# Performance work log

Measured on AMD Instinct MI355X. Metric: run time of the kernel, lower is better.

The kernel has to match this reference:

```python
"""One inference step of a 4-layer hybrid chunk-causal streaming encoder.

Each layer: RMSNorm -> one combined input projection whose columns are split among three
parallel branches (sliding-window GQA with per-head sinks + ALiBi, short gated depthwise
convolution, 4-head cross-attention into 256 memory tokens). Each branch output is multiplied
by a SiLU gate path, projected to D_MODEL, the three are merged with per-channel sigmoid gates
computed from the normalised input, then one output projection and a residual add. One final RMSNorm.

Inputs:
  x_prompt (BATCH, SEQ, D_MODEL), x_sample (DEC_BATCH, DEC_SEQ, D_MODEL)
  cache_attn_k / cache_attn_v (DEPTH, DEC_BATCH, min(WINDOW, PAST_LEN), N_KV_HEADS, HEAD_DIM)
  cache_conv (DEPTH, DEC_BATCH, CONV_K-1, CONV_W)
  cache_mem_k / cache_mem_v (DEPTH, DEC_BATCH, N_MEM, X_HEADS, X_HEAD_DIM)
  mem_prompt (BATCH, N_MEM, D_MODEL), then the weights.
Returns the tuple:
  y_prompt (BATCH, SEQ, D_MODEL), y_sample (DEC_BATCH, DEC_SEQ, D_MODEL),
  new_attn_k_prompt, new_attn_v_prompt (DEPTH, BATCH, min(WINDOW, SEQ), N_KV_HEADS, HEAD_DIM),
  new_conv_prompt (DEPTH, BATCH, CONV_K-1, CONV_W),
  new_mem_k_prompt, new_mem_v_prompt (DEPTH, BATCH, N_MEM, X_HEADS, X_HEAD_DIM),
  new_attn_k_sample, new_attn_v_sample (DEPTH, DEC_BATCH, DEC_SEQ, N_KV_HEADS, HEAD_DIM),
  new_conv_sample (DEPTH, DEC_BATCH, CONV_K-1, CONV_W)
"""
import jax, jax.numpy as jnp
from jax import lax
import numpy as np


D_MODEL = 1024
BATCH = 2
SEQ = 8192
DEPTH = 4
DEC_BATCH = 8
DEC_SEQ = 32
PAST_LEN = 4096

CHUNK = 64
WINDOW = 128
N_HEADS = 8
N_KV_HEADS = 2
HEAD_DIM = 64
ATT_W = N_HEADS * HEAD_DIM
KV_W = N_KV_HEADS * HEAD_DIM
CONV_W = 512
CONV_K = 3
X_HEADS = 4
X_HEAD_DIM = 128
X_W = X_HEADS * X_HEAD_DIM
N_MEM = 256
N_BRANCH = 3
EPS = 1e-6
SPLIT_SIZES = (ATT_W, KV_W, KV_W, ATT_W, CONV_W, CONV_W, CONV_W, CONV_W, X_W, X_W, N_BRANCH * D_MODEL)
IN_W = sum(SPLIT_SIZES)
SPLIT_POINTS = tuple(int(p) for p in np.cumsum(SPLIT_SIZES)[:-1])


def rmsnorm(x, g):
    x32 = x.astype(jnp.float32)
    y = x32 * lax.rsqrt(jnp.mean(x32 * x32, axis=-1, keepdims=True) + EPS)
    return (y * g.astype(jnp.float32)).astype(x.dtype)


def alibi_slopes(n):
    return jnp.power(2.0, -8.0 * jnp.arange(1, n + 1, dtype=jnp.float32) / n)


def band_attention(q, kb, vb, qpos, kpos, valid, sink):
    B, N, Q, H, D = q.shape
    G = H // N_KV_HEADS
    qg = q.reshape(B, N, Q, N_KV_HEADS, G, D)
    s = jnp.einsum('bnqkgd,bnskd->bnkgqs', qg, kb).astype(jnp.float32) * (D ** -0.5)
    dist = jnp.abs(qpos[:, :, None] - kpos[:, None, :]).astype(jnp.float32)
    slope = alibi_slopes(H).reshape(N_KV_HEADS, G)[None, None, :, :, None, None]
    s = s - slope * dist[None, :, None, None, :, :]
    s = jnp.where(valid[None, :, None, None, None, :], s, -jnp.inf)
    sink_b = sink.astype(jnp.float32).reshape(N_KV_HEADS, G)[None, None, :, :, None, None]
    m = jnp.maximum(jnp.max(s, axis=-1, keepdims=True), sink_b)
    p = jnp.exp(s - m)
    p = p / (jnp.sum(p, axis=-1, keepdims=True) + jnp.exp(sink_b - m))
    o = jnp.einsum('bnkgqs,bnskd->bnqkgd', p.astype(vb.dtype), vb)
    return o.reshape(B, N, Q, H * D)


def prompt_window_attention(q, k, v, sink):
    B, S = q.shape[:2]
    nc = S // CHUNK
    lb = WINDOW // CHUNK
    pad = ((0, 0), (WINDOW, 0), (0, 0), (0, 0))
    kp = jnp.pad(k, pad).reshape(B, nc + lb, CHUNK, N_KV_HEADS, HEAD_DIM)
    vp = jnp.pad(v, pad).reshape(B, nc + lb, CHUNK, N_KV_HEADS, HEAD_DIM)
    kb = jnp.concatenate([kp[:, j:j + nc] for j in range(lb + 1)], axis=2)
    vb = jnp.concatenate([vp[:, j:j + nc] for j in range(lb + 1)], axis=2)
    qb = q.reshape(B, nc, CHUNK, N_HEADS, HEAD_DIM)
    c0 = jnp.arange(nc)[:, None] * CHUNK
    qpos = c0 + jnp.arange(CHUNK)[None, :]
    kpos = c0 - WINDOW + jnp.arange((lb + 1) * CHUNK)[None, :]
    o = band_attention(qb, kb, vb, qpos, kpos, kpos >= 0, sink)
    return o.reshape(B, S, ATT_W)


def sample_window_attention(q, k, v, ck, cv, sink):
    B, T = q.shape[:2]
    W = ck.shape[1]
    kb = jnp.concatenate([ck, k], axis=1)[:, None]
    vb = jnp.concatenate([cv, v], axis=1)[:, None]
    qpos = (PAST_LEN + jnp.arange(T))[None, :]
    kpos = (PAST_LEN - W + jnp.arange(W + T))[None, :]
    valid = jnp.ones((1, W + T), dtype=bool)
    o = band_attention(q[:, None], kb, vb, qpos, kpos, valid, sink)
    return o.reshape(B, T, ATT_W)


def conv3(up, w, b):
    T = up.shape[1] - (CONV_K - 1)
    return sum(up[:, j:j + T] * w[j] for j in range(CONV_K)) + b


def memory_kv(mem, g, wk, wv):
    B, M = mem.shape[:2]
    mn = rmsnorm(mem, g)
    mk = (mn @ wk).reshape(B, M, X_HEADS, X_HEAD_DIM)
    mv = (mn @ wv).reshape(B, M, X_HEADS, X_HEAD_DIM)
    return mk, mv


def cross_attention(q, mk, mv):
    B, T = q.shape[:2]
    s = jnp.einsum('bthd,bmhd->bhtm', q, mk).astype(jnp.float32) * (X_HEAD_DIM ** -0.5)
    p = jax.nn.softmax(s, axis=-1).astype(mv.dtype)
    return jnp.einsum('bhtm,bmhd->bthd', p, mv).reshape(B, T, X_W)


def split_inputs(x, g, w):
    return jnp.split(rmsnorm(x, g) @ w, SPLIT_POINTS, axis=-1)


def merge_branches(attn, ga, conv, bb, gb, xattn, gx, mg, w_pa, w_pb, w_px, w_out):
    ya = (attn * jax.nn.silu(ga)) @ w_pa
    yb = (bb * conv * jax.nn.silu(gb)) @ w_pb
    yx = (xattn * jax.nn.silu(gx)) @ w_px
    sa, sb, sx = jnp.split(jax.nn.sigmoid(mg), N_BRANCH, axis=-1)
    return (sa * ya + sb * yb + sx * yx) @ w_out


def setup_inputs(seed: int = 0) -> dict:
    key = jax.random.key(seed)
    ks = jax.random.split(key, 24)
    f32 = jnp.float32
    win = min(WINDOW, PAST_LEN)
    nrm = lambda k, shape, s: (jax.random.normal(k, shape, f32) * s).astype(f32)
    return {
        'x_prompt': nrm(ks[0], (BATCH, SEQ, D_MODEL), 1.0),
        'x_sample': nrm(ks[1], (DEC_BATCH, DEC_SEQ, D_MODEL), 1.0),
        'cache_attn_k': nrm(ks[2], (DEPTH, DEC_BATCH, win, N_KV_HEADS, HEAD_DIM), 1.0),
        'cache_attn_v': nrm(ks[3], (DEPTH, DEC_BATCH, win, N_KV_HEADS, HEAD_DIM), 1.0),
        'cache_conv': nrm(ks[4], (DEPTH, DEC_BATCH, CONV_K - 1, CONV_W), 1.0),
        'cache_mem_k': nrm(ks[5], (DEPTH, DEC_BATCH, N_MEM, X_HEADS, X_HEAD_DIM), 1.0),
        'cache_mem_v': nrm(ks[6], (DEPTH, DEC_BATCH, N_MEM, X_HEADS, X_HEAD_DIM), 1.0),
        'mem_prompt': nrm(ks[7], (BATCH, N_MEM, D_MODEL), 1.0),
        'norm_g': 1.0 + nrm(ks[8], (DEPTH, D_MODEL), 0.02),
        'w_in': nrm(ks[9], (DEPTH, D_MODEL, IN_W), D_MODEL ** -0.5),
        'attn_sink': nrm(ks[10], (DEPTH, N_HEADS), 0.5),
        'w_pa': nrm(ks[11], (DEPTH, ATT_W, D_MODEL), ATT_W ** -0.5),
        'conv_w': nrm(ks[12], (DEPTH, CONV_K, CONV_W), CONV_K ** -0.5),
        'conv_b': nrm(ks[13], (DEPTH, CONV_W), 0.01),
        'w_pb': nrm(ks[14], (DEPTH, CONV_W, D_MODEL), CONV_W ** -0.5),
        'mem_norm_g': 1.0 + nrm(ks[15], (DEPTH, D_MODEL), 0.02),
        'w_mk': nrm(ks[16], (DEPTH, D_MODEL, X_W), D_MODEL ** -0.5),
        'w_mv': nrm(ks[17], (DEPTH, D_MODEL, X_W), D_MODEL ** -0.5),
        'w_px': nrm(ks[18], (DEPTH, X_W, D_MODEL), X_W ** -0.5),
        'w_out': nrm(ks[19], (DEPTH, D_MODEL, D_MODEL), D_MODEL ** -0.5),
        'final_g': 1.0 + nrm(ks[20], (D_MODEL,), 0.02),
    }


def reference(x_prompt, x_sample, cache_attn_k, cache_attn_v, cache_conv, cache_mem_k, cache_mem_v,
              mem_prompt, norm_g, w_in, attn_sink, w_pa, conv_w, conv_b, w_pb, mem_norm_g,
              w_mk, w_mv, w_px, w_out, final_g):
    xp = x_prompt
    xs = x_sample
    Bp, S = xp.shape[:2]
    Bs, T = xs.shape[:2]
    win_p = min(WINDOW, S)
    pk, pv, pc, pmk, pmv = [], [], [], [], []
    sk, sv, sc = [], [], []
    for l in range(DEPTH):
        q, k, v, ga, bb, cc, hh, gb, xq, gx, mg = split_inputs(xp, norm_g[l], w_in[l])
        q = q.reshape(Bp, S, N_HEADS, HEAD_DIM)
        k = k.reshape(Bp, S, N_KV_HEADS, HEAD_DIM)
        v = v.reshape(Bp, S, N_KV_HEADS, HEAD_DIM)
        attn = prompt_window_attention(q, k, v, attn_sink[l])
        up = jnp.pad(cc * hh, ((0, 0), (CONV_K - 1, 0), (0, 0)))
        conv = conv3(up, conv_w[l], conv_b[l])
        mk, mv = memory_kv(mem_prompt, mem_norm_g[l], w_mk[l], w_mv[l])
        xattn = cross_attention(xq.reshape(Bp, S, X_HEADS, X_HEAD_DIM), mk, mv)
        xp = xp + merge_branches(attn, ga, conv, bb, gb, xattn, gx, mg, w_pa[l], w_pb[l], w_px[l], w_out[l])
        pk.append(k[:, S - win_p:])
        pv.append(v[:, S - win_p:])
        pc.append(up[:, up.shape[1] - (CONV_K - 1):])
        pmk.append(mk)
        pmv.append(mv)
        q, k, v, ga, bb, cc, hh, gb, xq, gx, mg = split_inputs(xs, norm_g[l], w_in[l])
        q = q.reshape(Bs, T, N_HEADS, HEAD_DIM)
        k = k.reshape(Bs, T, N_KV_HEADS, HEAD_DIM)
        v = v.reshape(Bs, T, N_KV_HEADS, HEAD_DIM)
        attn = sample_window_attention(q, k, v, cache_attn_k[l], cache_attn_v[l], attn_sink[l])
        up = jnp.concatenate([cache_conv[l].astype(cc.dtype), cc * hh], axis=1)
        conv = conv3(up, conv_w[l], conv_b[l])
        xattn = cross_attention(xq.reshape(Bs, T, X_HEADS, X_HEAD_DIM), cache_mem_k[l], cache_mem_v[l])
        xs = xs + merge_branches(attn, ga, conv, bb, gb, xattn, gx, mg, w_pa[l], w_pb[l], w_px[l], w_out[l])
        sk.append(k)
        sv.append(v)
        sc.append(up[:, up.shape[1] - (CONV_K - 1):])
    y_prompt = rmsnorm(xp, final_g)
    y_sample = rmsnorm(xs, final_g)
    return (y_prompt, y_sample,
            jnp.stack(pk), jnp.stack(pv), jnp.stack(pc), jnp.stack(pmk), jnp.stack(pmv),
            jnp.stack(sk), jnp.stack(sv), jnp.stack(sc))
```

## Files before the change

kernel.hip:

```cpp
#include <hip/hip_runtime.h>
#include <hip/hip_bf16.h>
#include <cstdio>
#include <cstdint>

#ifndef MK_N_LAUNCHES
#define MK_N_LAUNCHES 1
#endif
#ifndef PROBE_DUP
#define PROBE_DUP 0
#endif

constexpr int DM = 1024, NBATCH = 2, SEQ = 8192, DEPTH = 4, DECB = 8, DECS = 32;
constexpr int MP = NBATCH * SEQ, MS = DECB * DECS, MT = MP + MS;
constexpr int NIN = 7424;
constexpr int NMEM = 256, MEMROWS = NBATCH * NMEM;
constexpr float EPS = 1e-6f;
constexpr float LOG2E = 1.4426950408889634f;
constexpr float QSCALE = 0.125f * LOG2E;

constexpr size_t O_YP = 0, O_YS = 16777216, O_KP = 17039360, O_VP = 17170432, O_CP = 17301504, O_MKP = 17309696, O_MVP = 18358272,
                 O_KS = 19406848, O_VS = 19537920, O_CS = 19668992, O_TOTAL = 19701760;

constexpr size_t MiB = 1u << 20;
constexpr size_t WS_CTL = 0, CTL_ZERO_BYTES = 1 * MiB;
constexpr size_t WS_SS = 256 * 1024;
constexpr size_t WS_WIN = 2 * MiB;
constexpr size_t WS_WP = 60 * MiB;
constexpr size_t WS_WO = 72 * MiB;
constexpr size_t WS_WM = 80 * MiB;
constexpr size_t WS_XB = 88 * MiB;
constexpr size_t WS_MEMB = 121 * MiB;
constexpr size_t WS_RMEM = 122 * MiB;
constexpr size_t WS_CKB = 123 * MiB, WS_CVB = 124 * MiB;
constexpr size_t WS_CMK = 125 * MiB, WS_CMV = 133 * MiB;
constexpr size_t WS_MK = 141 * MiB, WS_MV = 143 * MiB;
constexpr size_t WS_MG = 145 * MiB;
constexpr size_t WS_ABX = 243 * MiB;
constexpr size_t WS_Q = 292 * MiB, WS_GA = 309 * MiB, WS_U = 326 * MiB, WS_WB = 343 * MiB, WS_XQ = 360 * MiB, WS_GX = 377 * MiB;
constexpr size_t WS_K = 394 * MiB, WS_V = 399 * MiB;
constexpr size_t WS_ZF = 292 * MiB;
constexpr size_t WS_ZB = 404 * MiB;
constexpr size_t WS_END = 437 * MiB;
static_assert(WS_SS + 5 * (size_t)MT * 4 <= CTL_ZERO_BYTES, "SS inside memset region");
static_assert(WS_WIN + (size_t)4 * NIN * 1024 * 2 <= WS_WP && WS_XB + (size_t)MT * 1024 * 2 <= WS_MEMB && WS_MG + (size_t)MT * 3072 * 2 <= WS_ABX &&
              WS_ABX + (size_t)MT * 1536 * 2 <= WS_Q && WS_Q + (size_t)MT * 512 * 2 <= WS_GA && WS_K + (size_t)MT * 128 * 2 <= WS_V && WS_V + (size_t)MT * 128 * 2 <= WS_END &&
              WS_ZF + (size_t)MT * 1024 * 4 <= WS_K && WS_ZB + (size_t)MT * 1024 * 2 <= WS_END, "ws map");

typedef unsigned short bf16_t;
typedef short bf16x8 __attribute__((ext_vector_type(8)));
typedef short s16x4 __attribute__((ext_vector_type(4)));
typedef float f32x4 __attribute__((ext_vector_type(4)));
typedef float f32x16 __attribute__((ext_vector_type(16)));
typedef unsigned u32x4 __attribute__((ext_vector_type(4)));
typedef unsigned u32x2 __attribute__((ext_vector_type(2)));
#define LAS __attribute__((address_space(3)))
#define GAS __attribute__((address_space(1)))

__device__ __forceinline__ unsigned cvt_pk_bf16(float lo, float hi) { unsigned r; asm volatile("v_cvt_pk_bf16_f32 %0, %1, %2" : "=v"(r) : "v"(lo), "v"(hi)); return r; }
__device__ __forceinline__ float bf_lo(unsigned w) { return __uint_as_float(w << 16); }
__device__ __forceinline__ float bf_hi(unsigned w) { return __uint_as_float(w & 0xffff0000u); }
__device__ __forceinline__ float sigmoidf_(float x) { return __builtin_amdgcn_rcpf(1.f + __builtin_amdgcn_exp2f(-x * LOG2E)); }
__device__ __forceinline__ float siluf_(float x) { return x * sigmoidf_(x); }
__device__ __forceinline__ void st8(bf16_t* p, f32x4 v0, f32x4 v1) { u32x4 w; w.x = cvt_pk_bf16(v0[0], v0[1]); w.y = cvt_pk_bf16(v0[2], v0[3]); w.z = cvt_pk_bf16(v1[0], v1[1]); w.w = cvt_pk_bf16(v1[2], v1[3]); *(u32x4*)p = w; }

__device__ __forceinline__ void st8_wt(bf16_t* p, f32x4 v0, f32x4 v1) { u32x4 w; w.x = cvt_pk_bf16(v0[0], v0[1]); w.y = cvt_pk_bf16(v0[2], v0[3]); w.z = cvt_pk_bf16(v1[0], v1[1]); w.w = cvt_pk_bf16(v1[2], v1[3]);
    asm volatile("global_store_dwordx4 %0, %1, off sc1\n\ts_nop 1" :: "v"(p), "v"(w) : "memory"); }

namespace pg8 {
constexpr int BM = 256, BK = 64, HALF = 128, HTB = HALF * BK * 2, STAGE_BYTES = 8 * HTB, NXCD = 8, WGM = 8;
__host__ __device__ __forceinline__ int lds_byte(int r, int c) { const int st = (r >> 4) * 2 + (c >> 5), rr = r & 15, cc = c & 31, ob = rr * 64 + cc * 2; return st * 1024 + (ob ^ (((ob >> 9) & 1) << 5)); }
__host__ __device__ __forceinline__ void stage_rc(int b, int& R, int& C) { const int st = b / 1024, sb = b % 1024, swz = sb ^ (((sb >> 9) & 1) << 5); R = (st >> 1) * 16 + swz / 64; C = (st & 1) * 32 + (swz % 64) / 2; }
__host__ __device__ __forceinline__ int perm32(int rho) { const int n = rho >> 4, i = rho & 15; return 8 * (i >> 2) + 4 * n + (i & 3); }

struct Unit { int pm, pn, z; };
struct Gemm { const char* A; const char* B; int lda, ldb, K; long azstep, bzstep; };

struct Sched {
    int nM, nN, nwg, G, c, nz, nextra;
    __device__ void init(int M, int N, int G_, int c_, int nz_, int nextra_) { nM = M / BM; nN = N / BM; nwg = nM * nN; G = G_; c = c_; nz = nz_; nextra = nextra_; }
    __device__ bool next(int i, Unit& u) const {
        const int round = i / nz; u.z = i - round * nz;
        const long L = (long)round * G + c; if (L >= nwg + nextra) return false;
        if (L >= nwg) { const int j = (int)(L - nwg); u.pm = j & 1; u.pn = j >> 1; u.z = 1; return true; }
        int wgid = (int)L; { const int q = nwg / NXCD, r = nwg % NXCD, xcd = wgid % NXCD, off = wgid / NXCD; wgid = (xcd < r ? xcd * (q + 1) : r * (q + 1) + (xcd - r) * q) + off; }
        const int nig = WGM * nN, gid = wgid / nig, fm = gid * WGM, gsz = (nM - fm) < WGM ? (nM - fm) : WGM;
        u.pm = fm + ((wgid % nig) % gsz); u.pn = (wgid % nig) / gsz; return true;
    }
};

struct SchedS {
    int pm, pn0, pnstep, npn, nz;
    __device__ bool next(int i, Unit& u) const { const int round = i / nz; const int pn = pn0 + round * pnstep; if (pn >= npn) return false; u.pm = pm; u.pn = pn; u.z = i - round * nz; return true; }
};

template <class Epi, class SchedT, bool ALIGN_EPI, bool SP2>
__device__ __forceinline__ void gemm_phase(LAS unsigned char* lds, const Gemm g, const SchedT& S, const Epi& E) {
    int tid = threadIdx.x; asm volatile("" : "+v"(tid));
    const int wid = __builtin_amdgcn_readfirstlane(tid >> 6), lane = tid & 63, wr = wid >> 2, wc = wid & 3, fr = lane & 15, fq = lane >> 4;
    const int nt = g.K / BK;
    unsigned voffA[2], voffB[2];
#pragma unroll
    for (int i = 0; i < 2; ++i) { int R, C; stage_rc(tid * 16 + i * 8192, R, C); const int Rb = Epi::PERM ? ((R & ~31) + perm32(R & 31)) : R;
        voffA[i] = (unsigned)(R * g.lda + C) * 2u; voffB[i] = (unsigned)(Rb * g.ldb + C) * 2u; }
    const size_t kstep = (size_t)(BK * 2);
    const size_t hstepA = (size_t)HALF * g.lda * 2, hstepB = (size_t)HALF * g.ldb * 2;
    const size_t tstepA = 2 * hstepA, tstepB = 2 * hstepB;
    const unsigned ldsw = (unsigned)wid * 1024u;
    const int aoff = lds_byte(wr * 64 + fr, fq * 8), boff = lds_byte(wc * 32 + fr, fq * 8);
#define PG8_SA(b, h) (((b) * 2 + (h)) * HTB)
#define PG8_SB(b, h) ((4 + (b) * 2 + (h)) * HTB)
#define PG8_STAGE(bufoff, gbase, voff) do { _Pragma("unroll") for (int _i = 0; _i < 2; ++_i) \
        __builtin_amdgcn_global_load_lds((const unsigned*)((const char*)(gbase) + (voff)[_i]), (LAS unsigned*)(lds + (bufoff) + ldsw + _i * 8192), 16, 0, 0); } while (0)
#define PG8_LDA(dst, b, h) do { _Pragma("unroll") for (int m = 0; m < 4; ++m) _Pragma("unroll") for (int k = 0; k < 2; ++k) dst[m][k] = *(const LAS bf16x8*)(lds + PG8_SA(b, h) + aoff + m * 2048 + k * 1024); } while (0)
#define PG8_LDB(dst, b, h) do { _Pragma("unroll") for (int n = 0; n < 2; ++n) _Pragma("unroll") for (int k = 0; k < 2; ++k) dst[n][k] = *(const LAS bf16x8*)(lds + PG8_SB(b, h) + boff + n * 2048 + k * 1024); } while (0)
#define PG8_MMA(ai, bj, At, Bt) do { __builtin_amdgcn_s_setprio(1); _Pragma("unroll") for (int m = 0; m < 4; ++m) _Pragma("unroll") for (int n = 0; n < 2; ++n) _Pragma("unroll") for (int k = 0; k < 2; ++k) \
        acc[ai][bj][m][n] = __builtin_amdgcn_mfma_f32_16x16x32_bf16(Bt[n][k], At[m][k], acc[ai][bj][m][n], 0, 0, 0); __builtin_amdgcn_s_setprio(0); } while (0)
#define PG8_WAIT_V(n) asm volatile("s_waitcnt vmcnt(" #n ")" ::: "memory")
#define PG8_WAIT_L(n) asm volatile("s_waitcnt lgkmcnt(" #n ")" ::: "memory")
#define PG8_BAR __builtin_amdgcn_s_barrier()
#define PG8_SCHED __builtin_amdgcn_sched_barrier(0)
    Unit cur, nxt; int ui = 0;
    if (!S.next(0, cur)) return;
    f32x4 acc[2][2][4][2];
#pragma unroll
    for (int a = 0; a < 2; ++a)
#pragma unroll
        for (int b = 0; b < 2; ++b)
#pragma unroll
            for (int m = 0; m < 4; ++m)
#pragma unroll
                for (int n = 0; n < 2; ++n) acc[a][b][m][n] = (f32x4){0.f, 0.f, 0.f, 0.f};
    bf16x8 At[4][2], B0[2][2], B1[2][2];
    const char* cA = g.A + (size_t)cur.pm * tstepA + (long)cur.z * g.azstep; const char* cB = g.B + (size_t)cur.pn * tstepB + (long)cur.z * g.bzstep;
    if constexpr (SP2) {
        PG8_STAGE(PG8_SB(0, 0), cB, voffB); PG8_STAGE(PG8_SB(0, 1), cB + hstepB, voffB); PG8_STAGE(PG8_SA(0, 0), cA, voffA); PG8_STAGE(PG8_SA(0, 1), cA + hstepA, voffA);
        if (wr == 1) PG8_BAR;
        PG8_WAIT_V(2); PG8_BAR;
        PG8_STAGE(PG8_SB(1, 0), cB + kstep, voffB); PG8_STAGE(PG8_SA(1, 0), cA + kstep, voffA); PG8_STAGE(PG8_SB(1, 1), cB + hstepB + kstep, voffB);
        PG8_WAIT_V(6); PG8_BAR;
    } else {
        PG8_STAGE(PG8_SB(0, 0), cB, voffB); PG8_STAGE(PG8_SA(0, 0), cA, voffA); PG8_STAGE(PG8_SB(0, 1), cB + hstepB, voffB); PG8_STAGE(PG8_SA(0, 1), cA + hstepA, voffA);
        if (wr == 1) PG8_BAR;
        PG8_WAIT_V(4); PG8_BAR;
        PG8_STAGE(PG8_SB(1, 0), cB + kstep, voffB); PG8_STAGE(PG8_SA(1, 0), cA + kstep, voffA); PG8_STAGE(PG8_SB(1, 1), cB + hstepB + kstep, voffB);
        PG8_WAIT_V(6); PG8_BAR;
    }
    for (;;) {
        const bool has_next = S.next(ui + 1, nxt);
        const char* nA = has_next ? g.A + (size_t)nxt.pm * tstepA + (long)nxt.z * g.azstep : cA; const char* nB = has_next ? g.B + (size_t)nxt.pn * tstepB + (long)nxt.z * g.bzstep : cB;
        for (int t = 0; t < nt; t += 2) {
            const bool last = (t == nt - 2);
            const char* a1 = cA + (size_t)(t + 1) * kstep;
            const char* a2 = last ? nA : cA + (size_t)(t + 2) * kstep; const char* b2 = last ? nB : cB + (size_t)(t + 2) * kstep;
            const char* a3 = a2 + kstep; const char* b3 = b2 + kstep;
            if constexpr (SP2) {
            PG8_LDB(B0, 0, 0); PG8_LDB(B1, 0, 1); PG8_SCHED; PG8_LDA(At, 0, 0); PG8_STAGE(PG8_SA(1, 1), a1 + hstepA, voffA);
            PG8_WAIT_V(8); PG8_WAIT_L(0); PG8_BAR; PG8_MMA(0, 0, At, B0); PG8_MMA(0, 1, At, B1); PG8_BAR; PG8_SCHED;
            PG8_LDA(At, 0, 1); PG8_STAGE(PG8_SB(0, 0), b2, voffB); PG8_STAGE(PG8_SB(0, 1), b2 + hstepB, voffB); PG8_STAGE(PG8_SA(0, 0), a2, voffA);
            PG8_WAIT_V(8); PG8_WAIT_L(0); PG8_BAR; PG8_MMA(1, 0, At, B0); PG8_MMA(1, 1, At, B1); PG8_BAR; PG8_SCHED;
            PG8_LDB(B0, 1, 0); PG8_LDB(B1, 1, 1); PG8_SCHED; PG8_LDA(At, 1, 0); PG8_STAGE(PG8_SA(0, 1), a2 + hstepA, voffA);
            PG8_WAIT_V(8); PG8_WAIT_L(0); PG8_BAR; PG8_MMA(0, 0, At, B0); PG8_MMA(0, 1, At, B1); PG8_BAR; PG8_SCHED;
            PG8_LDA(At, 1, 1); PG8_STAGE(PG8_SB(1, 0), b3, voffB); PG8_STAGE(PG8_SB(1, 1), b3 + hstepB, voffB); PG8_STAGE(PG8_SA(1, 0), a3, voffA);
            PG8_WAIT_V(8); PG8_WAIT_L(0); PG8_BAR; PG8_MMA(1, 0, At, B0); PG8_MMA(1, 1, At, B1); PG8_BAR; PG8_SCHED;
            } else {
            PG8_LDB(B0, 0, 0); PG8_SCHED; PG8_LDA(At, 0, 0); PG8_STAGE(PG8_SA(1, 1), a1 + hstepA, voffA);
            PG8_WAIT_L(8); PG8_BAR; PG8_WAIT_L(0); PG8_MMA(0, 0, At, B0); PG8_BAR; PG8_SCHED;
            PG8_LDB(B1, 0, 1); PG8_STAGE(PG8_SB(0, 0), b2, voffB);
            PG8_BAR; PG8_WAIT_L(0); PG8_MMA(0, 1, At, B1); PG8_BAR;
            PG8_LDA(At, 0, 1); PG8_STAGE(PG8_SA(0, 0), a2, voffA);
            PG8_BAR; PG8_WAIT_L(0); PG8_MMA(1, 0, At, B0); PG8_BAR; PG8_SCHED;
            PG8_STAGE(PG8_SB(0, 1), b2 + hstepB, voffB);
            PG8_WAIT_V(6); PG8_BAR; PG8_MMA(1, 1, At, B1); PG8_BAR;
            PG8_LDB(B0, 1, 0); PG8_SCHED; PG8_LDA(At, 1, 0); PG8_STAGE(PG8_SA(0, 1), a2 + hstepA, voffA);
            PG8_WAIT_L(8); PG8_BAR; PG8_WAIT_L(0); PG8_MMA(0, 0, At, B0); PG8_BAR; PG8_SCHED;
            PG8_LDB(B1, 1, 1); PG8_STAGE(PG8_SB(1, 0), b3, voffB);
            PG8_BAR; PG8_WAIT_L(0); PG8_MMA(0, 1, At, B1); PG8_BAR;
            PG8_LDA(At, 1, 1); PG8_STAGE(PG8_SA(1, 0), a3, voffA);
            PG8_BAR; PG8_WAIT_L(0); PG8_MMA(1, 0, At, B0); PG8_BAR; PG8_SCHED;
            PG8_STAGE(PG8_SB(1, 1), b3 + hstepB, voffB);
            PG8_WAIT_V(6); PG8_BAR; PG8_MMA(1, 1, At, B1); PG8_BAR;
            }
        }
        if constexpr (ALIGN_EPI) { if (wr == 0) PG8_BAR; }
        const bool keep = E(acc, cur, wr, wc, fr, fq);
        if (!has_next) break;
        if (!keep) {
#pragma unroll
        for (int a = 0; a < 2; ++a)
#pragma unroll
            for (int b = 0; b < 2; ++b)
#pragma unroll
                for (int m = 0; m < 4; ++m)
#pragma unroll
                    for (int n = 0; n < 2; ++n) acc[a][b][m][n] = (f32x4){0.f, 0.f, 0.f, 0.f};
        }
        cur = nxt; cA = nA; cB = nB; ++ui;
        if constexpr (ALIGN_EPI) { if (wr == 1) PG8_BAR; }
    }
    PG8_WAIT_V(0);
    if constexpr (!ALIGN_EPI) { if (wr == 0) PG8_BAR; }
    PG8_BAR;
#undef PG8_SA
#undef PG8_SB
#undef PG8_STAGE
#undef PG8_LDA
#undef PG8_LDB
#undef PG8_MMA
#undef PG8_WAIT_V
#undef PG8_WAIT_L
#undef PG8_BAR
#undef PG8_SCHED
}
}

struct EpiIn {
    static constexpr bool PERM = true;
    int layer; const float* ss; const float* rmem;
    bf16_t *Q, *Kb, *Vb, *GA, *U, *WB, *XQ, *GX, *MG, *MK, *MV; float* out;
    __device__ __forceinline__ bool operator()(f32x4 (&acc)[2][2][4][2], const pg8::Unit& u, int wr, int wc, int fr, int fq) const {
        int rowt = wr * 64 + fr, cl = wc * 32 + 8 * fq; asm volatile("" : "+v"(rowt), "+v"(cl));
        if (u.z == 1) {
            const int l = u.pn >> 2, q = u.pn & 3; bf16_t* dst = (q < 2 ? MK : MV) + (size_t)l * 512 * 512 + (q & 1) * 256 + cl; float* fo = out + (q < 2 ? O_MKP : O_MVP) + (size_t)l * 512 * 512 + (q & 1) * 256 + cl;
#pragma unroll
            for (int ai = 0; ai < 2; ++ai)
#pragma unroll
                for (int m = 0; m < 4; ++m) { const int row = u.pm * 256 + ai * 128 + rowt + m * 16; const float rs = rmem[row];
#pragma unroll
                    for (int bj = 0; bj < 2; ++bj) { const f32x4 v0 = acc[ai][bj][m][0] * rs, v1 = acc[ai][bj][m][1] * rs;
                        st8(dst + (size_t)row * 512 + bj * 128, v0, v1); *(f32x4*)(fo + (size_t)row * 512 + bj * 128) = v0; *(f32x4*)(fo + (size_t)row * 512 + bj * 128 + 4) = v1; }
                    asm volatile("" ::: "memory"); }
            return false;
        }
        const int pn = u.pn;
        bf16_t* o0; bf16_t* o1; int ld = 512, mode = 0; float sc = 1.f;
        if (pn < 2) { o0 = Q + pn * 256 + cl; o1 = o0 + 128; sc = QSCALE; }
        else if (pn == 2) { o0 = Kb + cl; o1 = Vb + cl; ld = 128; }
        else if (pn < 5) { o0 = GA + (pn - 3) * 256 + cl; o1 = o0 + 128; mode = 1; }
        else if (pn < 9) { o0 = U + (pn - 5) * 128 + cl; o1 = o0; mode = 3; }
        else if (pn < 13) { o0 = WB + (pn - 9) * 128 + cl; o1 = o0; mode = 4; }
        else if (pn < 15) { o0 = XQ + (pn - 13) * 256 + cl; o1 = o0 + 128; }
        else if (pn < 17) { o0 = GX + (pn - 15) * 256 + cl; o1 = o0 + 128; mode = 1; }
        else { o0 = MG + (pn - 17) * 256 + cl; o1 = o0 + 128; ld = 3072; mode = 2; }
        const float* ssr = ss + (size_t)u.pm * 256 + rowt;
#pragma unroll
        for (int ai = 0; ai < 2; ++ai)
#pragma unroll
            for (int m = 0; m < 4; ++m) {
                const int rt = ai * 128 + rowt + m * 16; const size_t roff = ((size_t)u.pm * 256 + rt) * ld; const float rs = rsqrtf(ssr[ai * 128 + m * 16] * (1.0f / 1024.0f) + EPS) * sc;
                f32x4 a00 = acc[ai][0][m][0] * rs, a01 = acc[ai][0][m][1] * rs, a10 = acc[ai][1][m][0] * rs, a11 = acc[ai][1][m][1] * rs;
                if (mode >= 3) {
                    if (mode == 3) { a00 = a00 * a10; a01 = a01 * a11; }
                    else {
#pragma unroll
                        for (int e = 0; e < 4; ++e) { a00[e] = a00[e] * siluf_(a10[e]); a01[e] = a01[e] * siluf_(a11[e]); } }
                    st8(o0 + roff, a00, a01);
                } else {
                    if (mode == 1) {
#pragma unroll
                        for (int e = 0; e < 4; ++e) { a00[e] = siluf_(a00[e]); a01[e] = siluf_(a01[e]); a10[e] = siluf_(a10[e]); a11[e] = siluf_(a11[e]); } }
                    else if (mode == 2) {
#pragma unroll
                        for (int e = 0; e < 4; ++e) { a00[e] = sigmoidf_(a00[e]); a01[e] = sigmoidf_(a01[e]); a10[e] = sigmoidf_(a10[e]); a11[e] = sigmoidf_(a11[e]); } }
                    st8(o0 + roff, a00, a01); st8(o1 + roff, a10, a11);
                }
                asm volatile("" ::: "memory");
            }
        const bool lastp = (u.pm == 31 || u.pm == 63), samp = (u.pm == 64);
        if ((pn == 2 || (pn >= 5 && pn < 9)) && (lastp || samp)) {
            const int bp = u.pm == 63 ? 1 : 0;
#pragma unroll
            for (int ai = 0; ai < 2; ++ai)
#pragma unroll
                for (int m = 0; m < 4; ++m) {
                    const int rt = ai * 128 + rowt + m * 16; const float rs = rsqrtf(ssr[ai * 128 + m * 16] * (1.0f / 1024.0f) + EPS);
                    const f32x4 a00 = acc[ai][0][m][0] * rs, a01 = acc[ai][0][m][1] * rs, a10 = acc[ai][1][m][0] * rs, a11 = acc[ai][1][m][1] * rs;
                    if (pn == 2) {
                        if (samp) { const size_t o = ((size_t)layer * 256 + rt) * 128 + cl; *(f32x4*)(out + O_KS + o) = a00; *(f32x4*)(out + O_KS + o + 4) = a01; *(f32x4*)(out + O_VS + o) = a10; *(f32x4*)(out + O_VS + o + 4) = a11; }
                        else if (ai == 1) { const size_t o = ((size_t)(layer * 2 + bp) * 128 + (rt - 128)) * 128 + cl;
                            *(f32x4*)(out + O_KP + o) = a00; *(f32x4*)(out + O_KP + o + 4) = a01; *(f32x4*)(out + O_VP + o) = a10; *(f32x4*)(out + O_VP + o + 4) = a11; }
                    } else {
                        const int ch = (pn - 5) * 128 + cl; const f32x4 u0 = a00 * a10, u1 = a01 * a11;
                        if (samp) { const int t = rt & 31, b = rt >> 5; if (t >= 30) { float* p = out + O_CS + ((size_t)(layer * 8 + b) * 2 + (t - 30)) * 512 + ch; *(f32x4*)p = u0; *(f32x4*)(p + 4) = u1; } }
                        else if (rt >= 254) { float* p = out + O_CP + ((size_t)(layer * 2 + bp) * 2 + (rt - 254)) * 512 + ch; *(f32x4*)p = u0; *(f32x4*)(p + 4) = u1; }
                    }
                    asm volatile("" ::: "memory");
                }
        }
        return false;
    }
};

struct EpiBranch {
    static constexpr bool PERM = true;
    const bf16_t* MG; bf16_t* ZB;
    __device__ __forceinline__ bool operator()(f32x4 (&acc)[2][2][4][2], const pg8::Unit& u, int wr, int wc, int fr, int fq) const {
        int rowt = wr * 64 + fr, cl = wc * 32 + 8 * fq; asm volatile("" : "+v"(rowt), "+v"(cl));
        const bf16_t* gp = MG + ((size_t)u.pm * 256 + rowt) * 3072 + u.z * 1024 + u.pn * 256 + cl;
        if (u.z < 2) {
#pragma unroll
            for (int ai = 0; ai < 2; ++ai)
#pragma unroll
                for (int m = 0; m < 4; ++m) {
#pragma unroll
                    for (int bj = 0; bj < 2; ++bj) { const bf16_t* g = gp + (size_t)(ai * 128 + m * 16) * 3072 + bj * 128;
                        const u32x4 ga = *(const u32x4*)g, gb = *(const u32x4*)(g + 1024);
#define RAT(x, y) ((x) * __builtin_amdgcn_rcpf(__builtin_fmaxf((y), 1e-30f)))
                        f32x4& v0 = acc[ai][bj][m][0]; f32x4& v1 = acc[ai][bj][m][1];
                        v0[0] *= RAT(bf_lo(ga.x), bf_lo(gb.x)); v0[1] *= RAT(bf_hi(ga.x), bf_hi(gb.x)); v0[2] *= RAT(bf_lo(ga.y), bf_lo(gb.y)); v0[3] *= RAT(bf_hi(ga.y), bf_hi(gb.y));
                        v1[0] *= RAT(bf_lo(ga.z), bf_lo(gb.z)); v1[1] *= RAT(bf_hi(ga.z), bf_hi(gb.z)); v1[2] *= RAT(bf_lo(ga.w), bf_lo(gb.w)); v1[3] *= RAT(bf_hi(ga.w), bf_hi(gb.w));
#undef RAT
                    }
                    asm volatile("" ::: "memory"); }
            return true;
        }
        bf16_t* zp = ZB + ((size_t)u.pm * 256 + rowt) * 1024 + u.pn * 256 + cl;
#pragma unroll
        for (int ai = 0; ai < 2; ++ai)
#pragma unroll
            for (int m = 0; m < 4; ++m) {
#pragma unroll
                for (int bj = 0; bj < 2; ++bj) { const u32x4 gw = *(const u32x4*)(gp + (size_t)(ai * 128 + m * 16) * 3072 + bj * 128);
                    f32x4 v0 = acc[ai][bj][m][0], v1 = acc[ai][bj][m][1];
                    v0[0] *= bf_lo(gw.x); v0[1] *= bf_hi(gw.x); v0[2] *= bf_lo(gw.y); v0[3] *= bf_hi(gw.y);
                    v1[0] *= bf_lo(gw.z); v1[1] *= bf_hi(gw.z); v1[2] *= bf_lo(gw.w); v1[3] *= bf_hi(gw.w);
                    st8(zp + (size_t)(ai * 128 + m * 16) * 1024 + bj * 128, v0, v1); }
                asm volatile("" ::: "memory"); }
        return false;
    }
};

struct EpiOut {
    static constexpr bool PERM = true;
    const float* xold_p; const float* xold_s; float* xnew; const bf16_t* XB; bf16_t* XBo; float* ssn;
    __device__ __forceinline__ bool operator()(f32x4 (&acc)[2][2][4][2], const pg8::Unit& u, int wr, int wc, int fr, int fq) const {
        int rowt = wr * 64 + fr, cl = wc * 32 + 8 * fq; asm volatile("" : "+v"(rowt), "+v"(cl));
#pragma unroll
        for (int ai = 0; ai < 2; ++ai)
#pragma unroll
            for (int m = 0; m < 4; ++m) { const size_t row = (size_t)u.pm * 256 + ai * 128 + rowt + m * 16; float sq = 0.f;
#pragma unroll
                for (int bj = 0; bj < 2; ++bj) { const int col = u.pn * 256 + bj * 128 + cl; f32x4 x0, x1;
                    if (xold_p) { const float* src = (row < (size_t)MP) ? xold_p + row * 1024 : xold_s + (row - MP) * 1024; x0 = *(const f32x4*)(src + col); x1 = *(const f32x4*)(src + col + 4); }
                    else { const u32x4 w = *(const u32x4*)(XB + row * 1024 + col); x0 = (f32x4){bf_lo(w.x), bf_hi(w.x), bf_lo(w.y), bf_hi(w.y)}; x1 = (f32x4){bf_lo(w.z), bf_hi(w.z), bf_lo(w.w), bf_hi(w.w)}; }
                    x0 += acc[ai][bj][m][0]; x1 += acc[ai][bj][m][1];
                    if (xnew) { *(f32x4*)(xnew + row * 1024 + col) = x0; *(f32x4*)(xnew + row * 1024 + col + 4) = x1; }
                    st8(XBo + row * 1024 + col, x0, x1);
                    sq += (x0[0] * x0[0] + x0[1] * x0[1]) + (x0[2] * x0[2] + x0[3] * x0[3]) + (x1[0] * x1[0] + x1[1] * x1[1]) + (x1[2] * x1[2] + x1[3] * x1[3]); }
                sq += __shfl_xor(sq, 16); sq += __shfl_xor(sq, 32);
                if (fq == 0) atomicAdd(ssn + row, sq); }
        return false;
    }
};

namespace wattn {
constexpr int SLOT = 8192;
constexpr int L_K = 0, L_V = 3 * SLOT, L_WS = 6 * SLOT, L_OST = L_WS + 8 * 256, L_END = L_OST + 8 * 4096;
__device__ __forceinline__ int crow(int r, int hi) { return (r & 3) + 8 * (r >> 2) + 4 * hi; }
struct Ptrs { const bf16_t *Q, *KB, *VB, *CKB, *CVB, *GA; bf16_t* ABX; const float* sink; };

__device__ __forceinline__ void pv(f32x16* o, int vb, bf16x8 pa0, bf16x8 pa1, bf16x8 pa2, bf16x8 pa3) {
#pragma unroll
    for (int d0 = 0; d0 < 2; ++d0) { s16x4 lo[4], hi[4];
#pragma unroll
        for (int ks = 0; ks < 4; ++ks) {
            asm volatile("ds_read_b64_tr_b16 %0,%1 offset:%c2" : "=&v"(lo[ks]) : "v"(vb), "i"(d0 * 4096 + ks * 1024) : "memory");
            asm volatile("ds_read_b64_tr_b16 %0,%1 offset:%c2" : "=&v"(hi[ks]) : "v"(vb), "i"(d0 * 4096 + ks * 1024 + 512) : "memory"); }
        asm volatile("s_waitcnt lgkmcnt(0)" ::: "memory"); __builtin_amdgcn_sched_barrier(0);
#define WPK(k) (bf16x8){lo[k][0], lo[k][1], lo[k][2], lo[k][3], hi[k][0], hi[k][1], hi[k][2], hi[k][3]}
        o[d0] = __builtin_amdgcn_mfma_f32_32x32x16_bf16(pa0, WPK(0), o[d0], 0, 0, 0);
        o[d0] = __builtin_amdgcn_mfma_f32_32x32x16_bf16(pa1, WPK(1), o[d0], 0, 0, 0);
        o[d0] = __builtin_amdgcn_mfma_f32_32x32x16_bf16(pa2, WPK(2), o[d0], 0, 0, 0);
        o[d0] = __builtin_amdgcn_mfma_f32_32x32x16_bf16(pa3, WPK(3), o[d0], 0, 0, 0);
#undef WPK
    }
}

__device__ __forceinline__ void unit(char* shm, const Ptrs& P, int layer, bool sample, int b, int c, int g) {
    int tid = threadIdx.x; asm volatile("" : "+v"(tid));
    const int lane = tid & 63, r32 = lane & 31, hi = lane >> 5; const int wid = __builtin_amdgcn_readfirstlane(tid >> 6);
    const int qrow0 = sample ? MP + 32 * b : b * SEQ + 64 * c;
    const int t0 = sample ? 0 : (c >= 2 ? 0 : 2 - c);
#pragma unroll
    for (int t = 0; t < 3; ++t) {
        if (t >= t0) {
            const bf16_t *kb, *vb; int clampr;
            if (sample && t < 2) { const size_t off = ((size_t)(layer * 8 + b) * 128 + 64 * t) * 128; kb = P.CKB + off; vb = P.CVB + off; clampr = 63; }
            else { const size_t row = sample ? (size_t)qrow0 : (size_t)(qrow0 - 128 + 64 * t); kb = P.KB + row * 128; vb = P.VB + row * 128; clampr = sample ? 31 : 63; }
            const int key = lane < clampr ? lane : clampr;
            const u32x4 kv = *(const u32x4*)(kb + (size_t)key * 128 + g * 64 + wid * 8);
            int vkey = 16 * (wid & 3) + (lane >> 2); vkey = vkey < clampr ? vkey : clampr; const int vd = (wid >> 2) * 32 + (lane & 3) * 8;
            const u32x4 vv = *(const u32x4*)(vb + (size_t)vkey * 128 + g * 64 + vd);
            *(u32x4*)(shm + L_K + t * SLOT + tid * 16) = kv;
            *(u32x4*)(shm + L_V + t * SLOT + tid * 16) = vv;
        }
    }
    __syncthreads();
    const int nrb = sample ? 1 : 2;
    if (wid < 4 * nrb) {
        const int j = sample ? wid : (wid >> 1), rb = sample ? 0 : (wid & 1);
        const int head = 4 * g + j, qi = rb * 32 + r32;
        const bf16_t* qp = P.Q + (size_t)(qrow0 + qi) * 512 + head * 64 + hi * 8;
        bf16x8 qr[4];
#pragma unroll
        for (int d0 = 0; d0 < 4; ++d0) qr[d0] = *(const bf16x8*)(qp + d0 * 16);
        f32x16 p[3][2];
#pragma unroll
        for (int t = 0; t < 3; ++t) {
            if (t >= t0) {
#pragma unroll
                for (int blk = 0; blk < 2; ++blk) { f32x16 a = {};
#pragma unroll
                    for (int d0 = 0; d0 < 4; ++d0) { const bf16x8 kf = *(const bf16x8*)(shm + L_K + t * SLOT + (2 * d0 + hi) * 1024 + (blk * 32 + r32) * 16);
                        a = __builtin_amdgcn_mfma_f32_32x32x16_bf16(kf, qr[d0], a, 0, 0, 0); }
                    p[t][blk] = a; }
            } else {
#pragma unroll
                for (int blk = 0; blk < 2; ++blk)
#pragma unroll
                    for (int r = 0; r < 16; ++r) p[t][blk][r] = -1e30f;
            }
        }
        const float slope2 = __builtin_amdgcn_exp2f(-(float)(head + 1)) * LOG2E;
        const float sink2 = P.sink[layer * 8 + head] * LOG2E;
        float basef = (float)(qi + 128 - 4 * hi); asm volatile("" : "+v"(basef));
        float mx = sink2;
#pragma unroll
        for (int t = 0; t < 3; ++t)
#pragma unroll
            for (int blk = 0; blk < 2; ++blk)
#pragma unroll
                for (int r = 0; r < 16; ++r) {
                    const float kc = (float)(64 * t + 32 * blk + (r & 3) + 8 * (r >> 2));
                    float s = p[t][blk][r] - slope2 * __builtin_fabsf(basef - kc);
                    if (sample && t == 2 && blk == 1) s = -1e30f;
                    if (t < t0) s = -1e30f;
                    p[t][blk][r] = s; mx = __builtin_fmaxf(mx, s);
                }
        { auto rr = __builtin_amdgcn_permlane32_swap(__float_as_uint(mx), __float_as_uint(mx), false, false); mx = __builtin_fmaxf(__uint_as_float(rr[0]), __uint_as_float(rr[1])); }
        float sum = 0.f;
#pragma unroll
        for (int t = 0; t < 3; ++t)
#pragma unroll
            for (int blk = 0; blk < 2; ++blk)
#pragma unroll
                for (int r = 0; r < 16; ++r) { const float e = __builtin_amdgcn_exp2f(p[t][blk][r] - mx); p[t][blk][r] = e; sum += e; }
        { auto rr = __builtin_amdgcn_permlane32_swap(__float_as_uint(sum), __float_as_uint(sum), false, false); sum = __uint_as_float(rr[0]) + __uint_as_float(rr[1]); }
        const float l = sum + __builtin_amdgcn_exp2f(sink2 - mx);
        f32x16 o[2]; o[0] = f32x16{}; o[1] = f32x16{};
        const int vb0 = (int)(unsigned)(uintptr_t)(shm + L_V) + ((lane >> 4) & 1) * 32 + (lane & 3) * 8 + (4 * hi + ((lane & 15) >> 2)) * 64;
#pragma unroll
        for (int t = 0; t < 3; ++t) {
            if (t >= t0) {
                u32x4 w0, w1, w2, w3;
#define PKW(P_, B_) cvt_pk_bf16(P_[B_], P_[B_ + 1])
                w0 = (u32x4){PKW(p[t][0], 0), PKW(p[t][0], 2), PKW(p[t][0], 4), PKW(p[t][0], 6)};
                w1 = (u32x4){PKW(p[t][0], 8), PKW(p[t][0], 10), PKW(p[t][0], 12), PKW(p[t][0], 14)};
                w2 = (u32x4){PKW(p[t][1], 0), PKW(p[t][1], 2), PKW(p[t][1], 4), PKW(p[t][1], 6)};
                w3 = (u32x4){PKW(p[t][1], 8), PKW(p[t][1], 10), PKW(p[t][1], 12), PKW(p[t][1], 14)};
#undef PKW
                pv(o, vb0 + t * SLOT, __builtin_bit_cast(bf16x8, w0), __builtin_bit_cast(bf16x8, w1), __builtin_bit_cast(bf16x8, w2), __builtin_bit_cast(bf16x8, w3));
            }
        }
        float* wsf = (float*)(shm + L_WS) + wid * 64;
        if (hi == 0) wsf[r32] = l;
        asm volatile("s_waitcnt lgkmcnt(0)" ::: "memory");
        bf16_t* stg = (bf16_t*)(shm + L_OST) + wid * 2048;
#pragma unroll
        for (int r = 0; r < 16; ++r) { const int orow = crow(r, hi); const float rl = __builtin_amdgcn_rcpf(wsf[orow]);
#pragma unroll
            for (int d0 = 0; d0 < 2; ++d0) { const float v = o[d0][r] * rl; stg[orow * 64 + d0 * 32 + r32] = (bf16_t)(cvt_pk_bf16(v, v) & 0xffffu); } }
        asm volatile("s_waitcnt lgkmcnt(0)" ::: "memory");
#pragma unroll
        for (int i = 0; i < 4; ++i) { const int row = i * 8 + (lane >> 3), ch = lane & 7;
            const u32x4 ov = *(const u32x4*)(stg + row * 64 + ch * 8);
            const size_t grow = (size_t)(qrow0 + rb * 32 + row);
            const u32x4 gv = *(const u32x4*)(P.GA + grow * 512 + head * 64 + ch * 8);
            u32x4 w;
            w.x = cvt_pk_bf16(bf_lo(ov.x) * bf_lo(gv.x), bf_hi(ov.x) * bf_hi(gv.x)); w.y = cvt_pk_bf16(bf_lo(ov.y) * bf_lo(gv.y), bf_hi(ov.y) * bf_hi(gv.y));
            w.z = cvt_pk_bf16(bf_lo(ov.z) * bf_lo(gv.z), bf_hi(ov.z) * bf_hi(gv.z)); w.w = cvt_pk_bf16(bf_lo(ov.w) * bf_lo(gv.w), bf_hi(ov.w) * bf_hi(gv.w));
            *(u32x4*)(P.ABX + grow * 1536 + head * 64 + ch * 8) = w; }
    }
    __syncthreads();
}
}

namespace xattn {
constexpr int D = 128, NW = 8, QBLK = 32, KVBLK = 64;
constexpr float SCALE = 0.088388347648318440f;
constexpr float THR = 0.f;
constexpr int LDQ = 512, LDK = 512;
constexpr size_t SHM_V = KVBLK * D * 2, SHM_K = KVBLK * D * 2, SHM_ATTN = 2 * SHM_V + 2 * SHM_K + NW * 64 * 4;
constexpr int L_OST2 = (int)SHM_ATTN;
#define KSWZ(row, colB) ((row) * 256 + ((colB) ^ (((row) & 7) << 4)))
#define SBAR() __builtin_amdgcn_sched_barrier(0)
__device__ __forceinline__ int crow(int r, int hi) { return (r & 3) + 8 * (r >> 2) + 4 * hi; }
__device__ __forceinline__ void partialSM(f32x16& p0, f32x16& p1, float& m_reg, float& mn, float& alpha) {
    constexpr float C = SCALE * 1.4426950408889634f;
    float pmax = p0[0];
#pragma unroll
    for (int r = 1; r < 16; ++r) pmax = fmaxf(pmax, p0[r]);
#pragma unroll
    for (int r = 0; r < 16; ++r) pmax = fmaxf(pmax, p1[r]);
    { auto rr = __builtin_amdgcn_permlane32_swap(__float_as_uint(pmax), __float_as_uint(pmax), false, false); pmax = fmaxf(__uint_as_float(rr[0]), __uint_as_float(rr[1])); }
    if (__builtin_expect(__all(pmax - m_reg <= THR / SCALE), 1)) { mn = m_reg; alpha = 1.f; }
    else { mn = fmaxf(m_reg, pmax); alpha = __builtin_amdgcn_exp2f((m_reg - mn) * C); m_reg = mn; }
    const float mnC = -mn * C;
#pragma unroll
    for (int r = 0; r < 16; ++r) p0[r] = fmaf(p0[r], C, mnC);
#pragma unroll
    for (int r = 0; r < 16; ++r) p1[r] = fmaf(p1[r], C, mnC);
#pragma unroll
    for (int r = 0; r < 16; ++r) p0[r] = __builtin_amdgcn_exp2f(p0[r]);
}
__device__ __forceinline__ void finishSM(f32x16& p0, f32x16& p1, float alpha, float& l_reg, bf16x8& pa0, bf16x8& pa1, bf16x8& pa2, bf16x8& pa3) {
#pragma unroll
    for (int r = 0; r < 16; ++r) p1[r] = __builtin_amdgcn_exp2f(p1[r]);
    float ps = 0;
#pragma unroll
    for (int r = 0; r < 16; ++r) ps += p0[r];
#pragma unroll
    for (int r = 0; r < 16; ++r) ps += p1[r];
    { auto rr = __builtin_amdgcn_permlane32_swap(__float_as_uint(ps), __float_as_uint(ps), false, false); ps = __uint_as_float(rr[0]) + __uint_as_float(rr[1]); }
    l_reg = l_reg * alpha + ps;
#define PK4(P, BASE, OUT) do { unsigned a0 = cvt_pk_bf16(P[BASE + 0], P[BASE + 1]), a1 = cvt_pk_bf16(P[BASE + 2], P[BASE + 3]);   \
    unsigned b0 = cvt_pk_bf16(P[BASE + 4], P[BASE + 5]), b1 = cvt_pk_bf16(P[BASE + 6], P[BASE + 7]);                              \
    auto r0 = __builtin_amdgcn_permlane32_swap(a0, b0, false, false); auto r1 = __builtin_amdgcn_permlane32_swap(a1, b1, false, false); \
    u32x4 w = {r0[0], r1[0], r0[1], r1[1]}; OUT = __builtin_bit_cast(bf16x8, w); } while (0)
    PK4(p0, 0, pa0); PK4(p0, 8, pa1); PK4(p1, 0, pa2); PK4(p1, 8, pa3);
#undef PK4
}
__device__ __forceinline__ void qkt(f32x16& p0, f32x16& p1, const char* Ks, const bf16x8* qr, int r32, int hi) {
    p0 = f32x16{}; p1 = f32x16{};
#pragma unroll
    for (int d0 = 0; d0 < 8; ++d0) { const int cb = (d0 * 16 + hi * 8) * 2;
        const bf16x8 b0 = *reinterpret_cast<const bf16x8*>(Ks + KSWZ(r32, cb));
        const bf16x8 b1 = *reinterpret_cast<const bf16x8*>(Ks + KSWZ(32 + r32, cb));
        p0 = __builtin_amdgcn_mfma_f32_32x32x16_bf16(b0, qr[d0], p0, 0, 0, 0);
        p1 = __builtin_amdgcn_mfma_f32_32x32x16_bf16(b1, qr[d0], p1, 0, 0, 0); }
}
__device__ __forceinline__ int v_st(int k, int c) { const int kk = (k & ~0xC) | ((k & 4) << 1) | ((k & 8) >> 1); return ((kk >> 3) * 4 + (c >> 5)) * 512 + ((kk & 7) * 32 + (c & 31)) * 2; }
__device__ __forceinline__ int v_rd_base(int lane) { return ((lane & 3) << 3) | (((lane >> 2) & 3) << 6) | (((lane >> 4) & 1) << 5) | (((lane >> 5) & 1) << 8); }
constexpr int v_rd_off(int d0, int ks, int half) { return d0 * 512 + ks * 4096 + half * 2048; }
template <int OFF> __device__ __forceinline__ s16x4 tr_read(int vb) { s16x4 r; asm volatile("ds_read_b64_tr_b16 %0, %1 offset:%2" : "=&v"(r) : "v"(vb), "i"(OFF) : "memory"); return r; }
template <int D0> __device__ __forceinline__ void pv_one(f32x16& od, int vb, bf16x8 pa0, bf16x8 pa1, bf16x8 pa2, bf16x8 pa3) {
    const s16x4 l0 = tr_read<v_rd_off(D0, 0, 0)>(vb), h0 = tr_read<v_rd_off(D0, 0, 1)>(vb), l1 = tr_read<v_rd_off(D0, 1, 0)>(vb), h1 = tr_read<v_rd_off(D0, 1, 1)>(vb);
    const s16x4 l2 = tr_read<v_rd_off(D0, 2, 0)>(vb), h2 = tr_read<v_rd_off(D0, 2, 1)>(vb), l3 = tr_read<v_rd_off(D0, 3, 0)>(vb), h3 = tr_read<v_rd_off(D0, 3, 1)>(vb);
    asm volatile("s_waitcnt lgkmcnt(0)" ::: "memory"); SBAR();
#define XPK(L, H) (bf16x8){L[0], L[1], L[2], L[3], H[0], H[1], H[2], H[3]}
    od = __builtin_amdgcn_mfma_f32_32x32x16_bf16(pa0, XPK(l0, h0), od, 0, 0, 0);
    od = __builtin_amdgcn_mfma_f32_32x32x16_bf16(pa1, XPK(l1, h1), od, 0, 0, 0);
    od = __builtin_amdgcn_mfma_f32_32x32x16_bf16(pa2, XPK(l2, h2), od, 0, 0, 0);
    od = __builtin_amdgcn_mfma_f32_32x32x16_bf16(pa3, XPK(l3, h3), od, 0, 0, 0);
#undef XPK
}
__device__ __forceinline__ void pv_d0(f32x16* o, int vb, bf16x8 pa0, bf16x8 pa1, bf16x8 pa2, bf16x8 pa3) {
    pv_one<0>(o[0], vb, pa0, pa1, pa2, pa3); pv_one<1>(o[1], vb, pa0, pa1, pa2, pa3); pv_one<2>(o[2], vb, pa0, pa1, pa2, pa3); pv_one<3>(o[3], vb, pa0, pa1, pa2, pa3);
}
__device__ __forceinline__ void body(const bf16_t* __restrict__ Qb, const bf16_t* __restrict__ Kh, const bf16_t* __restrict__ Vh, const bf16_t* __restrict__ Gb, bf16_t* __restrict__ Ob, int nvw, char* lds) {
    constexpr int seq = 256;
    int tid = threadIdx.x; asm volatile("" : "+v"(tid));
    const int wid = __builtin_amdgcn_readfirstlane(tid >> 6), lane = tid & 63, r32 = lane & 31, hi = lane >> 5;
    const int widq = wid < nvw ? wid : 0;
    char* V_lds = lds; char* K_lds = lds + 2 * SHM_V;
    float* ws = (float*)(lds + 2 * SHM_V + 2 * SHM_K) + wid * 64; float* li_l = ws; float* al_l = ws + 32;
    float m_reg = -1e30f, l_reg = 0; f32x16 o[4] = {}; bf16x8 qr[8];
    const bf16_t* Qw = Qb + (long)(widq * QBLK + r32) * LDQ + hi * 8;
#pragma unroll
    for (int d0 = 0; d0 < 8; ++d0) qr[d0] = *reinterpret_cast<const bf16x8*>(Qw + d0 * 16);
    const int sr = tid >> 4, sc = (tid & 15) * 8, vst0 = v_st(sr, sc), vst1 = v_st(32 + sr, sc);
    const int vb0 = (int)(unsigned)(uintptr_t)V_lds + v_rd_base(lane);
    struct { bf16x8 vs0, vs1, ks0, ks1; } sr_[2];
#define SLOAD(i, k0) do { sr_[i].vs0 = *reinterpret_cast<const bf16x8*>(&Vh[(long)((k0) + sr) * LDK + sc]); sr_[i].vs1 = *reinterpret_cast<const bf16x8*>(&Vh[(long)((k0) + 32 + sr) * LDK + sc]); \
    sr_[i].ks0 = *reinterpret_cast<const bf16x8*>(&Kh[(long)((k0) + sr) * LDK + sc]); sr_[i].ks1 = *reinterpret_cast<const bf16x8*>(&Kh[(long)((k0) + 32 + sr) * LDK + sc]); } while (0)
#define SWRITE(b, i) do { *(bf16x8*)(V_lds + (b) * SHM_V + vst0) = sr_[i].vs0;          \
    *(bf16x8*)(V_lds + (b) * SHM_V + vst1) = sr_[i].vs1; const int kc = sc * 2;               \
    *(bf16x8*)(K_lds + (b) * SHM_K + KSWZ(sr, kc)) = sr_[i].ks0;                       \
    *(bf16x8*)(K_lds + (b) * SHM_K + KSWZ(32 + sr, kc)) = sr_[i].ks1; } while (0)
#define SWAIT() asm volatile("s_waitcnt vmcnt(4)" ::: "memory")
#define RESC(a) do { if (__any((a) < 1.f)) { if (hi == 0) al_l[r32] = (a); asm volatile("s_waitcnt lgkmcnt(0)" ::: "memory"); \
    _Pragma("unroll") for (int d = 0; d < 4; ++d) _Pragma("unroll") for (int r = 0; r < 16; ++r) o[d][r] *= al_l[crow(r, hi)]; } } while (0)
    f32x16 pA0, pA1, pB0, pB1; float mnA, mnB, alA, alB; bf16x8 pa0, pa1, pa2, pa3; constexpr int NT = seq / KVBLK;
    constexpr int SE = 0, SO = 1;
    SLOAD(SE, 0); asm volatile("s_waitcnt vmcnt(0)" ::: "memory"); SWRITE(0, SE); __syncthreads();
    qkt(pA0, pA1, K_lds, qr, r32, hi); partialSM(pA0, pA1, m_reg, mnA, alA);
    SLOAD(SO, KVBLK); if (2 < NT) SLOAD(SE, 2 * KVBLK);
    SWAIT(); SWRITE(1, SO); __syncthreads();
#pragma unroll 1
    for (int j = 1; j + 1 < NT; j += 2) {
        SBAR(); qkt(pB0, pB1, K_lds + SHM_K, qr, r32, hi);
        finishSM(pA0, pA1, alA, l_reg, pa0, pa1, pa2, pa3); SBAR();
        SLOAD(SO, (j + 2) * KVBLK); SBAR();
        pv_d0(o, vb0, pa0, pa1, pa2, pa3); partialSM(pB0, pB1, m_reg, mnB, alB);
        __syncthreads(); SWAIT(); SWRITE(0, SE);
        RESC(alB); __syncthreads();
        SBAR(); qkt(pA0, pA1, K_lds, qr, r32, hi);
        finishSM(pB0, pB1, alB, l_reg, pa0, pa1, pa2, pa3); SBAR();
        if (j + 3 < NT) SLOAD(SE, (j + 3) * KVBLK); SBAR();
        pv_d0(o, vb0 + (int)SHM_V, pa0, pa1, pa2, pa3); partialSM(pA0, pA1, m_reg, mnA, alA);
        __syncthreads(); SWAIT(); SWRITE(1, SO);
        RESC(alA); __syncthreads();
    }
    SBAR(); qkt(pB0, pB1, K_lds + SHM_K, qr, r32, hi);
    finishSM(pA0, pA1, alA, l_reg, pa0, pa1, pa2, pa3); SBAR();
    pv_d0(o, vb0, pa0, pa1, pa2, pa3); partialSM(pB0, pB1, m_reg, mnB, alB);
    __syncthreads(); RESC(alB);
    finishSM(pB0, pB1, alB, l_reg, pa0, pa1, pa2, pa3); SBAR();
    pv_d0(o, vb0 + (int)SHM_V, pa0, pa1, pa2, pa3);
    if (hi == 0) li_l[r32] = l_reg; asm volatile("s_waitcnt lgkmcnt(0)" ::: "memory");
    bf16_t* stg = (bf16_t*)(wid < 4 ? K_lds + wid * 8192 : lds + L_OST2 + (wid - 4) * 8192);
#pragma unroll
    for (int r = 0; r < 16; ++r) { const int orow = crow(r, hi); const float rl = __builtin_amdgcn_rcpf(li_l[orow]);
#pragma unroll
        for (int d0 = 0; d0 < 4; ++d0) { const float v = o[d0][r] * rl; stg[orow * 128 + d0 * 32 + r32] = (bf16_t)(cvt_pk_bf16(v, v) & 0xffffu); } }
    asm volatile("s_waitcnt lgkmcnt(0)" ::: "memory");
    if (wid < nvw) {
#pragma unroll
        for (int i = 0; i < 8; ++i) { const int row = i * 4 + (lane >> 4), ch = lane & 15;
            const u32x4 ov = *(const u32x4*)(stg + row * 128 + ch * 8);
            const long grow = (long)(wid * QBLK + row);
            const u32x4 gv = *(const u32x4*)(Gb + grow * 512 + ch * 8);
            u32x4 w;
            w.x = cvt_pk_bf16(bf_lo(ov.x) * bf_lo(gv.x), bf_hi(ov.x) * bf_hi(gv.x)); w.y = cvt_pk_bf16(bf_lo(ov.y) * bf_lo(gv.y), bf_hi(ov.y) * bf_hi(gv.y));
            w.z = cvt_pk_bf16(bf_lo(ov.z) * bf_lo(gv.z), bf_hi(ov.z) * bf_hi(gv.z)); w.w = cvt_pk_bf16(bf_lo(ov.w) * bf_lo(gv.w), bf_hi(ov.w) * bf_hi(gv.w));
            *(u32x4*)(Ob + grow * 1536 + ch * 8) = w; }
    }
    __syncthreads();
#undef SLOAD
#undef SWRITE
#undef SWAIT
#undef RESC
}
#undef KSWZ
#undef SBAR
}

typedef GAS unsigned gu32;
#define RLX_AGENT __ATOMIC_RELAXED, __HIP_MEMORY_SCOPE_AGENT
#define XB_TMO      128
#define XB_XCNT(j)  (256  + 64 * (j))
#define XB_XSUB(j)  (1280 + 64 * (j))
#define XB_XGEN(j)  (2304 + 64 * (j))
#define XB_TOP      3328
#define XB_TOPGEN   3392
#define XCD_BAR_WORDS 3456
#define XB_SPIN_CAP (1u << 18)
__device__ __forceinline__ unsigned xb_ld(unsigned* p)              { return __hip_atomic_load(p, __ATOMIC_RELAXED, __HIP_MEMORY_SCOPE_AGENT); }
__device__ __forceinline__ unsigned xb_add(unsigned* p, unsigned v) { return __hip_atomic_fetch_add(p, v, __ATOMIC_RELAXED, __HIP_MEMORY_SCOPE_AGENT); }
__device__ __forceinline__ unsigned xb_xcc_id() { return (unsigned)__builtin_amdgcn_s_getreg((3 << 11) | 20) & 0xFu; }
#define XB_SPIN(cond, bar) do { unsigned _sp = 0; while (cond) { __builtin_amdgcn_s_sleep(1); \
    if ((++_sp & 255u) == 0u) { if (xb_ld(&(bar)[XB_TMO])) break; if (_sp > XB_SPIN_CAP) { atomicAdd(&(bar)[XB_TMO], 1u); break; } } } } while (0)
struct XcdBarrier { unsigned* bar; unsigned x; volatile LAS unsigned* st; };
__device__ __forceinline__ XcdBarrier xcd_barrier_post(unsigned* bar, volatile LAS unsigned* st) {
    XcdBarrier b; b.bar = bar; b.x = xb_xcc_id(); b.st = st;
    if (threadIdx.x == 0) (void)xb_add(&bar[XB_XCNT(b.x)], 1u);
    return b;
}
__device__ __forceinline__ void xcd_barrier_complete(unsigned* bar, unsigned x, unsigned& nloc, unsigned& nx) {
    const unsigned G = gridDim.x * gridDim.y * gridDim.z;
    unsigned sum, cnt, mine, sp = 0u;
    for (;;) {
        sum = 0u; cnt = 0u; mine = 0u;
#pragma unroll
        for (unsigned j = 0; j < 16; ++j) { const unsigned c = xb_ld(&bar[XB_XCNT(j)]); sum += c; cnt += (c > 0u) ? 1u : 0u; mine = (j == x) ? c : mine; }
        if (sum == G) break;
        __builtin_amdgcn_s_sleep(1);
        if ((++sp & 255u) == 0u) { if (xb_ld(&bar[XB_TMO])) break; if (sp > XB_SPIN_CAP) { atomicAdd(&bar[XB_TMO], 1u); break; } }
    }
    nloc = mine > 0u ? mine : 1u; nx = cnt > 0u ? cnt : 1u;
}
__device__ __forceinline__ void xcd_barrier(const XcdBarrier& b) {
    asm volatile("s_waitcnt vmcnt(0)" ::: "memory");
    __syncthreads();
    if (threadIdx.x == 0) {
        unsigned* bar = b.bar;
        __builtin_amdgcn_s_waitcnt(0);
        unsigned nloc = b.st[0], nx = b.st[1];
        if (nloc == 0u) { xcd_barrier_complete(bar, b.x, nloc, nx); b.st[0] = nloc; b.st[1] = nx; }
        const unsigned old = xb_add(&bar[XB_XSUB(b.x)], 1u);
        const unsigned gen = old / nloc;
        if (old + 1u == (gen + 1u) * nloc) {
            __builtin_amdgcn_fence(__ATOMIC_RELEASE, "agent");
            asm volatile("s_waitcnt vmcnt(0)" ::: "memory");
            const unsigned og = xb_add(&bar[XB_TOP], 1u);
            const unsigned tg = og / nx;
            if (og + 1u == (tg + 1u) * nx) xb_add(&bar[XB_TOPGEN], 1u);
            else XB_SPIN(xb_ld(&bar[XB_TOPGEN]) == tg, bar);
            __builtin_amdgcn_fence(__ATOMIC_ACQUIRE, "agent");
            xb_add(&bar[XB_XGEN(b.x)], 1u);
            asm volatile("s_waitcnt vmcnt(0)" ::: "memory");
        } else {
            XB_SPIN(xb_ld(&bar[XB_XGEN(b.x)]) == gen, bar);
            __builtin_amdgcn_fence(__ATOMIC_ACQUIRE, "agent");
            asm volatile("s_waitcnt vmcnt(0)" ::: "memory");
        }
    }
    __syncthreads();
}

__device__ __forceinline__ void s_barrier_n(unsigned* cnt, unsigned target, unsigned* tmo) {
    asm volatile("s_waitcnt vmcnt(0)" ::: "memory");
    __syncthreads();
    if (threadIdx.x == 0) {
        __builtin_amdgcn_fence(__ATOMIC_RELEASE, "agent");
        asm volatile("s_waitcnt vmcnt(0)" ::: "memory");
        (void)xb_add(cnt, 1u);
        unsigned sp = 0;
        while (xb_ld(cnt) < target) { __builtin_amdgcn_s_sleep(1); if (++sp > (1u << 22)) { atomicAdd(tmo, 1u); break; } }
        __builtin_amdgcn_fence(__ATOMIC_ACQUIRE, "agent");
        asm volatile("s_waitcnt vmcnt(0)" ::: "memory");
    }
    __syncthreads();
}

constexpr int NWAVES = 8;
constexpr int N_PHASES = 2 + 4 * DEPTH;
constexpr int CW_BAR = 4096;
constexpr int CW_SBAR = 8192;
constexpr int NS = 8;
constexpr int RING_BYTES = 131072, LDSCTL_OFF = RING_BYTES, MISC_OFF = LDSCTL_OFF + 320, LDS_BYTES = 147456;
static_assert(wattn::L_END <= RING_BYTES && xattn::L_OST2 + 4 * 8192 <= RING_BYTES, "phase scratch inside the ring");

struct Args { const void* in[21]; float* out; unsigned char* ws; int ph_lo, ph_hi; };

__device__ __forceinline__ float wave_sum(float v) {
#pragma unroll
    for (int o = 1; o < 64; o <<= 1) v += __shfl_xor(v, o);
    return v;
}
__device__ __forceinline__ void tr_item64(const float* W, int ldw, int k0, int ncol0, const float* gk, bf16_t* WT, int ldd, int drow0, int dcol0, int lane) {
    const int n4 = lane & 15, kq = lane >> 4;
    const float* src = W + (size_t)(k0 + 16 * kq) * ldw + ncol0 + 4 * n4;
    f32x4 v[16];
#pragma unroll
    for (int i = 0; i < 16; ++i) v[i] = *(const f32x4*)(src + (size_t)i * ldw);
    if (gk) { const f32x4* gp = (const f32x4*)(gk + k0 + 16 * kq);
#pragma unroll
        for (int q = 0; q < 4; ++q) { const f32x4 gq = gp[q];
#pragma unroll
            for (int e = 0; e < 4; ++e) v[4 * q + e] = v[4 * q + e] * gq[e]; } }
    bf16_t* d = WT + (size_t)(drow0 + 4 * n4) * ldd + dcol0 + k0 + 16 * kq;
#pragma unroll
    for (int j = 0; j < 4; ++j) {
        u32x4 lo, hi;
        lo.x = cvt_pk_bf16(v[0][j], v[1][j]); lo.y = cvt_pk_bf16(v[2][j], v[3][j]); lo.z = cvt_pk_bf16(v[4][j], v[5][j]); lo.w = cvt_pk_bf16(v[6][j], v[7][j]);
        hi.x = cvt_pk_bf16(v[8][j], v[9][j]); hi.y = cvt_pk_bf16(v[10][j], v[11][j]); hi.z = cvt_pk_bf16(v[12][j], v[13][j]); hi.w = cvt_pk_bf16(v[14][j], v[15][j]);
        *(u32x4*)(d + (size_t)j * ldd) = lo; *(u32x4*)(d + (size_t)j * ldd + 8) = hi; }
}
__device__ __forceinline__ int in_srcmap(int n) {
    if (n < 1280) return n;
    if (n < 2304) { const int i = (n - 1280) >> 8, w = (n - 1280) & 255; return w < 128 ? 1792 + 128 * i + w : 2304 + 128 * i + (w - 128); }
    if (n < 3328) { const int i = (n - 2304) >> 8, w = (n - 2304) & 255; return w < 128 ? 1280 + 128 * i + w : 2816 + 128 * i + (w - 128); }
    return n;
}
__device__ __forceinline__ float row_to_bf16(const float* xrow, bf16_t* orow, int lane) {
    const f32x4* xr = (const f32x4*)xrow + lane; f32x4 v[4]; float s = 0.f;
#pragma unroll
    for (int j = 0; j < 4; ++j) { v[j] = xr[64 * j]; s += (v[j][0] * v[j][0] + v[j][1] * v[j][1]) + (v[j][2] * v[j][2] + v[j][3] * v[j][3]); }
    u32x2* o8 = (u32x2*)orow + lane;
#pragma unroll
    for (int j = 0; j < 4; ++j) { u32x2 w; w.x = cvt_pk_bf16(v[j][0], v[j][1]); w.y = cvt_pk_bf16(v[j][2], v[j][3]); o8[64 * j] = w; }
    return wave_sum(s);
}

__global__ void __launch_bounds__(NWAVES * 64, 2) fwd_kernel(Args args) {
    extern __shared__ __attribute__((aligned(16))) unsigned char lds[];
    LAS unsigned char* ldsl = (LAS unsigned char*)lds;
    volatile LAS unsigned* MISC = (volatile LAS unsigned*)(ldsl + MISC_OFF);
    const int tid = threadIdx.x, lane = tid & 63, wave = __builtin_amdgcn_readfirstlane(tid >> 6);
    const int G = gridDim.x; const int bx = blockIdx.x; const int vcu = (G % 8 == 0) ? (bx % 8) * (G / 8) + bx / 8 : bx;
    unsigned char* ws = args.ws; float* out = args.out;
    unsigned* ctl = (unsigned*)(ws + WS_CTL);
    for (int u = tid; u < (LDS_BYTES - LDSCTL_OFF) / 4; u += NWAVES * 64) ((LAS unsigned*)(ldsl + LDSCTL_OFF))[u] = 0u;
    __syncthreads();
    XcdBarrier bar = xcd_barrier_post(ctl + CW_BAR, MISC + 8);
    const int lo = args.ph_lo, hi = args.ph_hi;
#define IN(k) (lo <= (k) && (k) < hi)
#define SEAM(k) do { if (IN(k) && IN((k) + 1)) { xcd_barrier(bar); if (PROBE_DUP & 32) xcd_barrier(bar); } } while (0)

    const float* x_prompt = (const float*)args.in[0]; const float* x_sample = (const float*)args.in[1];
    const float* cache_attn_k = (const float*)args.in[2]; const float* cache_attn_v = (const float*)args.in[3]; const float* cache_conv = (const float*)args.in[4];
    const float* cache_mem_k = (const float*)args.in[5]; const float* cache_mem_v = (const float*)args.in[6]; const float* mem_prompt = (const float*)args.in[7];
    const float* norm_g = (const float*)args.in[8]; const float* w_in = (const float*)args.in[9]; const float* attn_sink = (const float*)args.in[10];
    const float* w_pa = (const float*)args.in[11]; const float* conv_w = (const float*)args.in[12]; const float* conv_b = (const float*)args.in[13];
    const float* w_pb = (const float*)args.in[14]; const float* mem_norm_g = (const float*)args.in[15]; const float* w_mk = (const float*)args.in[16];
    const float* w_mv = (const float*)args.in[17]; const float* w_px = (const float*)args.in[18]; const float* w_out = (const float*)args.in[19]; const float* final_g = (const float*)args.in[20];

    float* SS = (float*)(ws + WS_SS);
    bf16_t* WIN = (bf16_t*)(ws + WS_WIN); bf16_t* WP = (bf16_t*)(ws + WS_WP); bf16_t* WO = (bf16_t*)(ws + WS_WO); bf16_t* WM = (bf16_t*)(ws + WS_WM);
    bf16_t* XB = (bf16_t*)(ws + WS_XB); bf16_t* MEMB = (bf16_t*)(ws + WS_MEMB); float* RMEM = (float*)(ws + WS_RMEM);
    bf16_t* CKB = (bf16_t*)(ws + WS_CKB); bf16_t* CVB = (bf16_t*)(ws + WS_CVB); bf16_t* CMK = (bf16_t*)(ws + WS_CMK); bf16_t* CMV = (bf16_t*)(ws + WS_CMV);
    bf16_t* MK = (bf16_t*)(ws + WS_MK); bf16_t* MV = (bf16_t*)(ws + WS_MV); bf16_t* MG = (bf16_t*)(ws + WS_MG); bf16_t* ABX = (bf16_t*)(ws + WS_ABX);
    bf16_t* Qb = (bf16_t*)(ws + WS_Q); bf16_t* GA = (bf16_t*)(ws + WS_GA); bf16_t* Ub = (bf16_t*)(ws + WS_U); bf16_t* WBb = (bf16_t*)(ws + WS_WB);
    bf16_t* XQ = (bf16_t*)(ws + WS_XQ); bf16_t* GX = (bf16_t*)(ws + WS_GX); bf16_t* Kb = (bf16_t*)(ws + WS_K); bf16_t* Vb = (bf16_t*)(ws + WS_V);
    float* ZF = (float*)(ws + WS_ZF); bf16_t* ZB = (bf16_t*)(ws + WS_ZB);
    const int gw = vcu * NWAVES + wave, NGW = G * NWAVES;

#ifndef NO_P0
    for (int rep_ = 0; rep_ < ((PROBE_DUP & 16) ? 2 : 1); ++rep_)
    if (IN(0)) {
        constexpr int I_IN = 16 * 116, I_P = 3 * 8 * 16, I_O = 16 * 16, I_M = 2 * 16 * 8, I_L = I_IN + I_P + I_O + I_M;
        for (int it = gw; it < DEPTH * I_L; it += NGW) {
            const int l = it / I_L; int r = it - l * I_L;
            if (r < I_IN) { const int kb = r / 116, nb = r - kb * 116; tr_item64(w_in + (size_t)l * 1024 * NIN, NIN, 64 * kb, in_srcmap(64 * nb), norm_g + l * 1024, WIN + (size_t)l * NIN * 1024, 1024, 64 * nb, 0, lane); continue; }
            r -= I_IN;
            if (r < I_P) { const int br = r / 128, q = r - br * 128, kb = q >> 4, nb = q & 15; const float* W = (br == 0 ? w_pa : br == 1 ? w_pb : w_px) + (size_t)l * 512 * 1024;
                tr_item64(W, 1024, 64 * kb, 64 * nb, nullptr, WP + (size_t)l * 1024 * 1536, 1536, 64 * nb, br * 512, lane); continue; }
            r -= I_P;
            if (r < I_O) { const int kb = r >> 4, nb = r & 15; tr_item64(w_out + (size_t)l * 1024 * 1024, 1024, 64 * kb, 64 * nb, nullptr, WO + (size_t)l * 1024 * 1024, 1024, 64 * nb, 0, lane); continue; }
            r -= I_O;
            { const int kv = r >> 7, q = r & 127, kb = q >> 3, nb = q & 7; const float* W = (kv == 0 ? w_mk : w_mv) + (size_t)l * 1024 * 512;
              tr_item64(W, 512, 64 * kb, 64 * nb, mem_norm_g + l * 1024, WM + (size_t)l * 1024 * 1024, 1024, kv * 512 + 64 * nb, 0, lane); }
        }
        for (int m = gw; m < MT; m += NGW) { const float* xr = m < MP ? x_prompt + (size_t)m * 1024 : x_sample + (size_t)(m - MP) * 1024;
            const float s = row_to_bf16(xr, XB + (size_t)m * 1024, lane); if (lane == 0) SS[m] = s; }
        for (int m = gw; m < MEMROWS; m += NGW) { const float s = row_to_bf16(mem_prompt + (size_t)m * 1024, MEMB + (size_t)m * 1024, lane); if (lane == 0) RMEM[m] = rsqrtf(s * (1.0f / 1024.0f) + EPS); }
        {
            const size_t n1 = (size_t)DEPTH * DECB * 128 * 128 / 8, n2 = (size_t)DEPTH * DECB * 256 * 512 / 8, ntot = 2 * n1 + 2 * n2;
            for (size_t i = (size_t)vcu * 512 + tid; i < ntot; i += (size_t)G * 512) {
                const float* s; bf16_t* d; size_t j = i;
                if (j < n1) { s = cache_attn_k; d = CKB; } else if ((j -= n1) < n1) { s = cache_attn_v; d = CVB; } else if ((j -= n1) < n2) { s = cache_mem_k; d = CMK; } else { j -= n2; s = cache_mem_v; d = CMV; }
                const f32x4 a = *(const f32x4*)(s + j * 8), b = *(const f32x4*)(s + j * 8 + 4); st8(d + j * 8, a, b);
            }
        }
    }
#endif
    SEAM(0);

    for (int layer = 0; layer < DEPTH; ++layer) {
        const int pbase = 1 + 4 * layer;
#ifndef NO_A
        for (int rep_ = 0; rep_ < ((PROBE_DUP & 1) ? 2 : 1); ++rep_)
        if (IN(pbase)) {
            pg8::Gemm g{(const char*)XB, (const char*)(WIN + (size_t)layer * NIN * 1024), 1024, 1024, 1024, (long)((const char*)MEMB - (const char*)XB), (long)((const char*)WM - (const char*)(WIN + (size_t)layer * NIN * 1024))};
            EpiIn E{layer, SS + (size_t)layer * MT, RMEM, Qb, Kb, Vb, GA, Ub, WBb, XQ, GX, MG, MK, MV, out};
            if (bx >= G - NS) {
                const int si = bx - (G - NS);
                if (layer > 0) {
                    { pg8::Gemm gc{(const char*)ABX, (const char*)(WP + (size_t)(layer - 1) * 1024 * 1536), 1536, 1536, 512, 1024, 1024};
                      pg8::SchedS Sc{64, si, NS, 4, 3}; EpiBranch Ec{MG, ZB};
                      pg8::gemm_phase<EpiBranch, pg8::SchedS, true, true>(ldsl, gc, Sc, Ec); }
                    s_barrier_n(ctl + CW_SBAR, (unsigned)(NS * (2 * layer - 1)), ctl + CW_BAR + XB_TMO);
                    { pg8::Gemm gd{(const char*)ZB, (const char*)(WO + (size_t)(layer - 1) * 1024 * 1024), 1024, 1024, 1024, 0, 0};
                      pg8::SchedS Sd{64, si, NS, 4, 1};
                      EpiOut Ed{layer == 1 ? x_prompt : nullptr, x_sample, nullptr, XB, XB, SS + (size_t)layer * MT};
                      pg8::gemm_phase<EpiOut, pg8::SchedS, true, true>(ldsl, gd, Sd, Ed); }
                    s_barrier_n(ctl + CW_SBAR, (unsigned)(NS * (2 * layer)), ctl + CW_BAR + XB_TMO);
                }
                pg8::SchedS Sa{64, si, NS, NIN / 256, 1};
                pg8::gemm_phase<EpiIn, pg8::SchedS, true, true>(ldsl, g, Sa, E);
            } else {
                pg8::Sched S; S.init(MP, NIN, G - NS, bx, 1, layer == 0 ? 32 : 0);
                pg8::gemm_phase<EpiIn, pg8::Sched, true, true>(ldsl, g, S, E);
            }
        }
#endif
        SEAM(pbase);
        for (int rep_ = 0; rep_ < ((PROBE_DUP & 2) ? 2 : 1); ++rep_)
        if (IN(pbase + 1)) {
            const wattn::Ptrs WPt{Qb, Kb, Vb, CKB, CVB, GA, ABX, attn_sink};
#ifndef NO_W
            for (int k_ = 0; k_ < 3; ++k_) { const int ui = k_ < 2 ? vcu + k_ * G : (vcu >= 32 && vcu < 48 ? 512 + (vcu - 32) : -1); if (ui < 0 || (k_ < 2 && ui >= 512)) continue;
                if (ui < 512) { const int g_ = ui & 1, bc = ui >> 1; wattn::unit((char*)lds, WPt, layer, false, bc >> 7, bc & 127, g_); }
                else { const int s = ui - 512; wattn::unit((char*)lds, WPt, layer, true, s >> 1, 0, s & 1); }
            }
#endif
#ifndef NO_X
            for (int k_ = 0; k_ < 2; ++k_) { const int ui = k_ == 0 ? vcu : (vcu >= 48 && vcu < 80 ? 256 + (vcu - 48) : -1); if (ui < 0 || (k_ == 0 && ui >= 256)) continue;
                if (ui < 256) { const int h = ui & 3, rest = ui >> 2, qb = rest & 31, b = rest >> 5; const size_t row0 = (size_t)b * SEQ + (size_t)qb * 256;
                    xattn::body(XQ + row0 * 512 + h * 128, MK + ((size_t)layer * 512 + b * 256) * 512 + h * 128, MV + ((size_t)layer * 512 + b * 256) * 512 + h * 128,
                                GX + row0 * 512 + h * 128, ABX + row0 * 1536 + 1024 + h * 128, 8, (char*)lds); }
                else { const int s = ui - 256, h = s & 3, b = s >> 2; const size_t row0 = (size_t)MP + 32 * b; const size_t co = ((size_t)(layer * DECB + b) * 256) * 512 + h * 128;
                    xattn::body(XQ + row0 * 512 + h * 128, CMK + co, CMV + co, GX + row0 * 512 + h * 128, ABX + row0 * 1536 + 1024 + h * 128, 1, (char*)lds); }
            }
#endif
#ifndef NO_CV
            for (int k_ = 0; k_ < 2; ++k_) { const int it = k_ == 0 ? vcu : (vcu >= 80 && vcu < 84 ? 256 + (vcu - 80) : -1); if (it < 0 || (k_ == 0 && it >= 256)) continue;
                const int ch = lane * 8; const int row0 = it * 64 + wave * 8;
                const float* cw = conv_w + (size_t)layer * 3 * 512 + ch; const float* cb = conv_b + (size_t)layer * 512 + ch;
                float w0[8], w1[8], w2[8], bb_[8], um2[8], um1[8];
#pragma unroll
                for (int e = 0; e < 8; ++e) { w0[e] = cw[e]; w1[e] = cw[512 + e]; w2[e] = cw[1024 + e]; bb_[e] = cb[e]; um2[e] = 0.f; um1[e] = 0.f; }
                if (row0 < MP) { const int pos = row0 & (SEQ - 1);
                    if (pos >= 2) { const u32x4 a = *(const u32x4*)(Ub + (size_t)(row0 - 2) * 512 + ch), b = *(const u32x4*)(Ub + (size_t)(row0 - 1) * 512 + ch);
                        um2[0] = bf_lo(a.x); um2[1] = bf_hi(a.x); um2[2] = bf_lo(a.y); um2[3] = bf_hi(a.y); um2[4] = bf_lo(a.z); um2[5] = bf_hi(a.z); um2[6] = bf_lo(a.w); um2[7] = bf_hi(a.w);
                        um1[0] = bf_lo(b.x); um1[1] = bf_hi(b.x); um1[2] = bf_lo(b.y); um1[3] = bf_hi(b.y); um1[4] = bf_lo(b.z); um1[5] = bf_hi(b.z); um1[6] = bf_lo(b.w); um1[7] = bf_hi(b.w); }
                } else { const int rs = row0 - MP, t = rs & 31, b = rs >> 5;
                    if (t >= 2) { const u32x4 a = *(const u32x4*)(Ub + (size_t)(row0 - 2) * 512 + ch), b2 = *(const u32x4*)(Ub + (size_t)(row0 - 1) * 512 + ch);
                        um2[0] = bf_lo(a.x); um2[1] = bf_hi(a.x); um2[2] = bf_lo(a.y); um2[3] = bf_hi(a.y); um2[4] = bf_lo(a.z); um2[5] = bf_hi(a.z); um2[6] = bf_lo(a.w); um2[7] = bf_hi(a.w);
                        um1[0] = bf_lo(b2.x); um1[1] = bf_hi(b2.x); um1[2] = bf_lo(b2.y); um1[3] = bf_hi(b2.y); um1[4] = bf_lo(b2.z); um1[5] = bf_hi(b2.z); um1[6] = bf_lo(b2.w); um1[7] = bf_hi(b2.w); }
                    else { const float* cc = cache_conv + ((size_t)(layer * DECB + b) * 2) * 512 + ch;
#pragma unroll
                        for (int e = 0; e < 8; ++e) { um2[e] = cc[e]; um1[e] = cc[512 + e]; } }
                }
#pragma unroll
                for (int rr = 0; rr < 8; ++rr) { const size_t row = (size_t)row0 + rr;
                    const u32x4 uu = *(const u32x4*)(Ub + row * 512 + ch), wb = *(const u32x4*)(WBb + row * 512 + ch);
                    float uc[8] = {bf_lo(uu.x), bf_hi(uu.x), bf_lo(uu.y), bf_hi(uu.y), bf_lo(uu.z), bf_hi(uu.z), bf_lo(uu.w), bf_hi(uu.w)};
                    const float wv[8] = {bf_lo(wb.x), bf_hi(wb.x), bf_lo(wb.y), bf_hi(wb.y), bf_lo(wb.z), bf_hi(wb.z), bf_lo(wb.w), bf_hi(wb.w)};
                    float ov[8];
#pragma unroll
                    for (int e = 0; e < 8; ++e) { ov[e] = wv[e] * (w0[e] * um2[e] + w1[e] * um1[e] + w2[e] * uc[e] + bb_[e]); um2[e] = um1[e]; um1[e] = uc[e]; }
                    u32x4 w; w.x = cvt_pk_bf16(ov[0], ov[1]); w.y = cvt_pk_bf16(ov[2], ov[3]); w.z = cvt_pk_bf16(ov[4], ov[5]); w.w = cvt_pk_bf16(ov[6], ov[7]);
                    *(u32x4*)(ABX + row * 1536 + 512 + ch) = w; }
            }
#endif
        }
        SEAM(pbase + 1);
#ifndef NO_C
        for (int rep_ = 0; rep_ < ((PROBE_DUP & 4) ? 2 : 1); ++rep_)
        if (IN(pbase + 2)) {
            pg8::Gemm g{(const char*)ABX, (const char*)(WP + (size_t)layer * 1024 * 1536), 1536, 1536, 512, 1024, 1024};
            pg8::Sched S; S.init(MP, 1024, G, bx, 3, 0);
            EpiBranch E{MG, ZB};
            pg8::gemm_phase<EpiBranch, pg8::Sched, true, true>(ldsl, g, S, E);
        }
#endif
        SEAM(pbase + 2);
#ifndef NO_D
        for (int rep_ = ((PROBE_DUP & 8) ? 0 : 1); rep_ < 2; ++rep_)
        if (IN(pbase + 3)) {
            pg8::Gemm g{(const char*)ZB, (const char*)(WO + (size_t)layer * 1024 * 1024), 1024, 1024, 1024, 0, 0};
            pg8::Sched S; S.init(MP, 1024, G, bx, 1, 0);
            EpiOut E{layer == 0 ? x_prompt : nullptr, x_sample, layer == DEPTH - 1 ? (rep_ ? out : ZF) : nullptr, XB, rep_ ? XB : ABX, SS + (size_t)(rep_ ? layer + 1 : 6) * MT};
            pg8::gemm_phase<EpiOut, pg8::Sched, true, true>(ldsl, g, S, E);
        }
#endif
        SEAM(pbase + 3);
    }
    if (IN(N_PHASES - 1)) {
        const float* ssf = SS + (size_t)DEPTH * MT;
        int m0, m1, mstep;
        if (bx >= G - NS) {
            const int si = bx - (G - NS);
            { pg8::Gemm gc{(const char*)ABX, (const char*)(WP + (size_t)(DEPTH - 1) * 1024 * 1536), 1536, 1536, 512, 1024, 1024};
              pg8::SchedS Sc{64, si, NS, 4, 3}; EpiBranch Ec{MG, ZB};
              pg8::gemm_phase<EpiBranch, pg8::SchedS, true, true>(ldsl, gc, Sc, Ec); }
            s_barrier_n(ctl + CW_SBAR, (unsigned)(NS * (2 * DEPTH - 1)), ctl + CW_BAR + XB_TMO);
            { pg8::Gemm gd{(const char*)ZB, (const char*)(WO + (size_t)(DEPTH - 1) * 1024 * 1024), 1024, 1024, 1024, 0, 0};
              pg8::SchedS Sd{64, si, NS, 4, 1};
              EpiOut Ed{nullptr, nullptr, out, XB, XB, SS + (size_t)DEPTH * MT};
              pg8::gemm_phase<EpiOut, pg8::SchedS, true, true>(ldsl, gd, Sd, Ed); }
            s_barrier_n(ctl + CW_SBAR, (unsigned)(NS * (2 * DEPTH)), ctl + CW_BAR + XB_TMO);
            m0 = MP + si * NWAVES + wave; m1 = MT; mstep = NS * NWAVES;
        } else { m0 = bx * NWAVES + wave; m1 = MP; mstep = (G - NS) * NWAVES; }
        f32x4 gv[4];
#pragma unroll
        for (int j = 0; j < 4; ++j) gv[j] = ((const f32x4*)final_g)[lane + 64 * j];
        for (int m = m0; m < m1; m += mstep) { const float r = rsqrtf(ssf[m] * (1.0f / 1024.0f) + EPS); f32x4* xr = (f32x4*)(out + (size_t)m * 1024) + lane;
#pragma unroll
            for (int j = 0; j < 4; ++j) xr[64 * j] = xr[64 * j] * r * gv[j]; }
    }
#undef IN
#undef SEAM
}

extern "C" void kernel_launch(void* const* d_in, const int* in_sizes, int n_in, void* d_out, int out_size, void* d_ws, size_t ws_size, hipStream_t stream) {
    static int grid = 0;
    if (grid == 0) {
        if (n_in != 21 || in_sizes[0] != MP * DM || out_size != (int)O_TOTAL || ws_size < WS_END) {
            fprintf(stderr, "kernel_launch: shape mismatch: n_in %d in0 %d out %d ws %zu (need %zu); nothing launched\n", n_in, n_in > 0 ? in_sizes[0] : -1, out_size, ws_size, (size_t)WS_END); grid = -1; return; }
        int dev = 0, cus = 0, per_cu = 0;
        if (hipGetDevice(&dev) != hipSuccess || hipDeviceGetAttribute(&cus, hipDeviceAttributeMultiprocessorCount, dev) != hipSuccess) { fprintf(stderr, "kernel_launch: device query failed\n"); grid = -1; return; }
        if (hipFuncSetAttribute((const void*)fwd_kernel, hipFuncAttributeMaxDynamicSharedMemorySize, LDS_BYTES) != hipSuccess) { fprintf(stderr, "kernel_launch: hipFuncSetAttribute failed\n"); grid = -1; return; }
        if (hipOccupancyMaxActiveBlocksPerMultiprocessor(&per_cu, (const void*)fwd_kernel, NWAVES * 64, LDS_BYTES) != hipSuccess || per_cu < 1) {
            fprintf(stderr, "kernel_launch: occupancy query reports %d workgroups per CU; nothing launched\n", per_cu); (void)hipGetLastError(); grid = -1; return; }
        (void)hipGetLastError();
        grid = cus;
    }
    if (grid < 0) return;
    if (hipMemsetAsync((char*)d_ws + WS_CTL, 0, CTL_ZERO_BYTES, stream) != hipSuccess) { fprintf(stderr, "kernel_launch: memset failed\n"); return; }
    Args a{};
    for (int i = 0; i < 21; ++i) a.in[i] = d_in[i];
    a.out = (float*)d_out; a.ws = (unsigned char*)d_ws;
#if MK_N_LAUNCHES == 1
    a.ph_lo = 0; a.ph_hi = N_PHASES;
    hipLaunchKernelGGL(fwd_kernel, dim3(grid), dim3(NWAVES * 64), LDS_BYTES, stream, a);
#else
    for (int p = 0; p < N_PHASES; ++p) { a.ph_lo = p; a.ph_hi = p + 1; hipLaunchKernelGGL(fwd_kernel, dim3(grid), dim3(NWAVES * 64), LDS_BYTES, stream, a); }
#endif
    const hipError_t le = hipPeekAtLastError();
    if (le != hipSuccess) fprintf(stderr, "kernel_launch: launch failed: %s\n", hipGetErrorName(le));
}
```

Baseline: 2.025 ms.

## Defer per-layer weight conversion into idle blocks of the previous layer's input GEMM

Phase 0 now converts only layer 0's weights, plus the memory K/V weights for every layer. The conversion for layer l+1 is handed to workgroups that would otherwise sit idle in the tail of layer l's input-projection GEMM schedule. Kernel arguments are read through the kernarg segment pointer in each phase instead of being held in registers across the whole persistent kernel, to lower SGPR/VGPR pressure. The idea is to shorten the serial prologue and reduce register use, at the cost of extra work inside the GEMM phase and a dependency on the tail-block count being right.

```diff
diff --git a/kernel.hip b/kernel.hip
--- a/kernel.hip
+++ b/kernel.hip
@@ -182,6 +182,7 @@
             }
         }
         if constexpr (ALIGN_EPI) { if (wr == 0) PG8_BAR; }
+        if constexpr (Epi::PROBE2X) { if (PROBE_DUP & 64) (void)E(acc, cur, wr, wc, fr, fq); }
         const bool keep = E(acc, cur, wr, wc, fr, fq);
         if (!has_next) break;
         if (!keep) {
@@ -214,7 +215,7 @@
 }
 
 struct EpiIn {
-    static constexpr bool PERM = true;
+    static constexpr bool PERM = true, PROBE2X = true;
     int layer; const float* ss; const float* rmem;
     bf16_t *Q, *Kb, *Vb, *GA, *U, *WB, *XQ, *GX, *MG, *MK, *MV; float* out;
     __device__ __forceinline__ bool operator()(f32x4 (&acc)[2][2][4][2], const pg8::Unit& u, int wr, int wc, int fr, int fq) const {
@@ -291,7 +292,7 @@
 };
 
 struct EpiBranch {
-    static constexpr bool PERM = true;
+    static constexpr bool PERM = true, PROBE2X = false;
     const bf16_t* MG; bf16_t* ZB;
     __device__ __forceinline__ bool operator()(f32x4 (&acc)[2][2][4][2], const pg8::Unit& u, int wr, int wc, int fr, int fq) const {
         int rowt = wr * 64 + fr, cl = wc * 32 + 8 * fq; asm volatile("" : "+v"(rowt), "+v"(cl));
@@ -330,7 +331,7 @@
 };
 
 struct EpiOut {
-    static constexpr bool PERM = true;
+    static constexpr bool PERM = true, PROBE2X = false;
     const float* xold_p; const float* xold_s; float* xnew; const bf16_t* XB; bf16_t* XBo; float* ssn;
     __device__ __forceinline__ bool operator()(f32x4 (&acc)[2][2][4][2], const pg8::Unit& u, int wr, int wc, int fr, int fq) const {
         int rowt = wr * 64 + fr, cl = wc * 32 + 8 * fq; asm volatile("" : "+v"(rowt), "+v"(cl));
@@ -762,63 +763,54 @@
     return wave_sum(s);
 }
 
+typedef const __attribute__((address_space(4))) Args* KArgs;
+#define PHASE_ARGS() KArgs ap = (KArgs)__builtin_amdgcn_kernarg_segment_ptr(); asm volatile("" : "+s"(ap)); unsigned char* const ws = ap->ws; float* const out = ap->out; (void)out
+#define INF(i) ((const float*)ap->in[i])
+#define WSP(T, off) ((T*)(ws + (off)))
+
 __global__ void __launch_bounds__(NWAVES * 64, 2) fwd_kernel(Args args) {
     extern __shared__ __attribute__((aligned(16))) unsigned char lds[];
     LAS unsigned char* ldsl = (LAS unsigned char*)lds;
     volatile LAS unsigned* MISC = (volatile LAS unsigned*)(ldsl + MISC_OFF);
     const int tid = threadIdx.x, lane = tid & 63, wave = __builtin_amdgcn_readfirstlane(tid >> 6);
     const int G = gridDim.x; const int bx = blockIdx.x; const int vcu = (G % 8 == 0) ? (bx % 8) * (G / 8) + bx / 8 : bx;
-    unsigned char* ws = args.ws; float* out = args.out;
-    unsigned* ctl = (unsigned*)(ws + WS_CTL);
+    unsigned* const ctl = (unsigned*)(args.ws + WS_CTL);
     for (int u = tid; u < (LDS_BYTES - LDSCTL_OFF) / 4; u += NWAVES * 64) ((LAS unsigned*)(ldsl + LDSCTL_OFF))[u] = 0u;
     __syncthreads();
     XcdBarrier bar = xcd_barrier_post(ctl + CW_BAR, MISC + 8);
     const int lo = args.ph_lo, hi = args.ph_hi;
 #define IN(k) (lo <= (k) && (k) < hi)
 #define SEAM(k) do { if (IN(k) && IN((k) + 1)) { xcd_barrier(bar); if (PROBE_DUP & 32) xcd_barrier(bar); } } while (0)
-
-    const float* x_prompt = (const float*)args.in[0]; const float* x_sample = (const float*)args.in[1];
-    const float* cache_attn_k = (const float*)args.in[2]; const float* cache_attn_v = (const float*)args.in[3]; const float* cache_conv = (const float*)args.in[4];
-    const float* cache_mem_k = (const float*)args.in[5]; const float* cache_mem_v = (const float*)args.in[6]; const float* mem_prompt = (const float*)args.in[7];
-    const float* norm_g = (const float*)args.in[8]; const float* w_in = (const float*)args.in[9]; const float* attn_sink = (const float*)args.in[10];
-    const float* w_pa = (const float*)args.in[11]; const float* conv_w = (const float*)args.in[12]; const float* conv_b = (const float*)args.in[13];
-    const float* w_pb = (const float*)args.in[14]; const float* mem_norm_g = (const float*)args.in[15]; const float* w_mk = (const float*)args.in[16];
-    const float* w_mv = (const float*)args.in[17]; const float* w_px = (const float*)args.in[18]; const float* w_out = (const float*)args.in[19]; const float* final_g = (const float*)args.in[20];
-
-    float* SS = (float*)(ws + WS_SS);
-    bf16_t* WIN = (bf16_t*)(ws + WS_WIN); bf16_t* WP = (bf16_t*)(ws + WS_WP); bf16_t* WO = (bf16_t*)(ws + WS_WO); bf16_t* WM = (bf16_t*)(ws + WS_WM);
-    bf16_t* XB = (bf16_t*)(ws + WS_XB); bf16_t* MEMB = (bf16_t*)(ws + WS_MEMB); float* RMEM = (float*)(ws + WS_RMEM);
-    bf16_t* CKB = (bf16_t*)(ws + WS_CKB); bf16_t* CVB = (bf16_t*)(ws + WS_CVB); bf16_t* CMK = (bf16_t*)(ws + WS_CMK); bf16_t* CMV = (bf16_t*)(ws + WS_CMV);
-    bf16_t* MK = (bf16_t*)(ws + WS_MK); bf16_t* MV = (bf16_t*)(ws + WS_MV); bf16_t* MG = (bf16_t*)(ws + WS_MG); bf16_t* ABX = (bf16_t*)(ws + WS_ABX);
-    bf16_t* Qb = (bf16_t*)(ws + WS_Q); bf16_t* GA = (bf16_t*)(ws + WS_GA); bf16_t* Ub = (bf16_t*)(ws + WS_U); bf16_t* WBb = (bf16_t*)(ws + WS_WB);
-    bf16_t* XQ = (bf16_t*)(ws + WS_XQ); bf16_t* GX = (bf16_t*)(ws + WS_GX); bf16_t* Kb = (bf16_t*)(ws + WS_K); bf16_t* Vb = (bf16_t*)(ws + WS_V);
-    float* ZF = (float*)(ws + WS_ZF); bf16_t* ZB = (bf16_t*)(ws + WS_ZB);
     const int gw = vcu * NWAVES + wave, NGW = G * NWAVES;
+
+    constexpr int CV_ALL = 16 * 116 + 3 * 8 * 16 + 16 * 16 + 2 * 16 * 8, CV_NOMEM = CV_ALL - 2 * 16 * 8;
+#define CONVERT_LAYER_WEIGHTS(L, W0_, NW_, R0_, R1_) do {   \
+        constexpr int I_IN = 16 * 116, I_P = 3 * 8 * 16, I_O = 16 * 16, I_M = 2 * 16 * 8, I_L = I_IN + I_P + I_O + I_M; const int l = (L); \
+        for (int r = (R0_) + (W0_); r < (R1_); r += (NW_)) { \
+            if (r < I_IN) { const int kb = r / 116, nb = r - kb * 116; tr_item64(INF(9) + (size_t)l * 1024 * NIN, NIN, 64 * kb, in_srcmap(64 * nb), INF(8) + l * 1024, WSP(bf16_t, WS_WIN) + (size_t)l * NIN * 1024, 1024, 64 * nb, 0, lane); } \
+            else if (r < I_IN + I_P) { const int r1 = r - I_IN, br = r1 / 128, q = r1 - br * 128, kb = q >> 4, nb = q & 15; const float* W = (br == 0 ? INF(11) : br == 1 ? INF(14) : INF(18)) + (size_t)l * 512 * 1024; \
+                tr_item64(W, 1024, 64 * kb, 64 * nb, nullptr, WSP(bf16_t, WS_WP) + (size_t)l * 1024 * 1536, 1536, 64 * nb, br * 512, lane); } \
+            else if (r < I_IN + I_P + I_O) { const int r2 = r - I_IN - I_P, kb = r2 >> 4, nb = r2 & 15; tr_item64(INF(19) + (size_t)l * 1024 * 1024, 1024, 64 * kb, 64 * nb, nullptr, WSP(bf16_t, WS_WO) + (size_t)l * 1024 * 1024, 1024, 64 * nb, 0, lane); } \
+            else { const int r3 = r - I_IN - I_P - I_O, kv = r3 >> 7, q = r3 & 127, kb = q >> 3, nb = q & 7; const float* W = (kv == 0 ? INF(16) : INF(17)) + (size_t)l * 1024 * 512; \
+                tr_item64(W, 512, 64 * kb, 64 * nb, INF(15) + l * 1024, WSP(bf16_t, WS_WM) + (size_t)l * 1024 * 1024, 1024, kv * 512 + 64 * nb, 0, lane); } \
+        } } while (0)
 
 #ifndef NO_P0
     for (int rep_ = 0; rep_ < ((PROBE_DUP & 16) ? 2 : 1); ++rep_)
     if (IN(0)) {
-        constexpr int I_IN = 16 * 116, I_P = 3 * 8 * 16, I_O = 16 * 16, I_M = 2 * 16 * 8, I_L = I_IN + I_P + I_O + I_M;
-        for (int it = gw; it < DEPTH * I_L; it += NGW) {
-            const int l = it / I_L; int r = it - l * I_L;
-            if (r < I_IN) { const int kb = r / 116, nb = r - kb * 116; tr_item64(w_in + (size_t)l * 1024 * NIN, NIN, 64 * kb, in_srcmap(64 * nb), norm_g + l * 1024, WIN + (size_t)l * NIN * 1024, 1024, 64 * nb, 0, lane); continue; }
-            r -= I_IN;
-            if (r < I_P) { const int br = r / 128, q = r - br * 128, kb = q >> 4, nb = q & 15; const float* W = (br == 0 ? w_pa : br == 1 ? w_pb : w_px) + (size_t)l * 512 * 1024;
-                tr_item64(W, 1024, 64 * kb, 64 * nb, nullptr, WP + (size_t)l * 1024 * 1536, 1536, 64 * nb, br * 512, lane); continue; }
-            r -= I_P;
-            if (r < I_O) { const int kb = r >> 4, nb = r & 15; tr_item64(w_out + (size_t)l * 1024 * 1024, 1024, 64 * kb, 64 * nb, nullptr, WO + (size_t)l * 1024 * 1024, 1024, 64 * nb, 0, lane); continue; }
-            r -= I_O;
-            { const int kv = r >> 7, q = r & 127, kb = q >> 3, nb = q & 7; const float* W = (kv == 0 ? w_mk : w_mv) + (size_t)l * 1024 * 512;
-              tr_item64(W, 512, 64 * kb, 64 * nb, mem_norm_g + l * 1024, WM + (size_t)l * 1024 * 1024, 1024, kv * 512 + 64 * nb, 0, lane); }
-        }
-        for (int m = gw; m < MT; m += NGW) { const float* xr = m < MP ? x_prompt + (size_t)m * 1024 : x_sample + (size_t)(m - MP) * 1024;
-            const float s = row_to_bf16(xr, XB + (size_t)m * 1024, lane); if (lane == 0) SS[m] = s; }
-        for (int m = gw; m < MEMROWS; m += NGW) { const float s = row_to_bf16(mem_prompt + (size_t)m * 1024, MEMB + (size_t)m * 1024, lane); if (lane == 0) RMEM[m] = rsqrtf(s * (1.0f / 1024.0f) + EPS); }
+        PHASE_ARGS();
+        CONVERT_LAYER_WEIGHTS(0, gw, NGW, 0, CV_ALL);
+        for (int l_ = 1; l_ < DEPTH; ++l_) CONVERT_LAYER_WEIGHTS(l_, gw, NGW, CV_NOMEM, CV_ALL);
+        { const float* x_prompt = INF(0); const float* x_sample = INF(1); bf16_t* XB = WSP(bf16_t, WS_XB); float* SS = WSP(float, WS_SS);
+          for (int m = gw; m < MT; m += NGW) { const float* xr = m < MP ? x_prompt + (size_t)m * 1024 : x_sample + (size_t)(m - MP) * 1024;
+            const float s = row_to_bf16(xr, XB + (size_t)m * 1024, lane); if (lane == 0) SS[m] = s; } }
+        { const float* mem_prompt = INF(7); bf16_t* MEMB = WSP(bf16_t, WS_MEMB); float* RMEM = WSP(float, WS_RMEM);
+          for (int m = gw; m < MEMROWS; m += NGW) { const float s = row_to_bf16(mem_prompt + (size_t)m * 1024, MEMB + (size_t)m * 1024, lane); if (lane == 0) RMEM[m] = rsqrtf(s * (1.0f / 1024.0f) + EPS); } }
         {
             const size_t n1 = (size_t)DEPTH * DECB * 128 * 128 / 8, n2 = (size_t)DEPTH * DECB * 256 * 512 / 8, ntot = 2 * n1 + 2 * n2;
             for (size_t i = (size_t)vcu * 512 + tid; i < ntot; i += (size_t)G * 512) {
                 const float* s; bf16_t* d; size_t j = i;
-                if (j < n1) { s = cache_attn_k; d = CKB; } else if ((j -= n1) < n1) { s = cache_attn_v; d = CVB; } else if ((j -= n1) < n2) { s = cache_mem_k; d = CMK; } else { j -= n2; s = cache_mem_v; d = CMV; }
+                if (j < n1) { s = INF(2); d = WSP(bf16_t, WS_CKB); } else if ((j -= n1) < n1) { s = INF(3); d = WSP(bf16_t, WS_CVB); } else if ((j -= n1) < n2) { s = INF(5); d = WSP(bf16_t, WS_CMK); } else { j -= n2; s = INF(6); d = WSP(bf16_t, WS_CMV); }
                 const f32x4 a = *(const f32x4*)(s + j * 8), b = *(const f32x4*)(s + j * 8 + 4); st8(d + j * 8, a, b);
             }
         }
@@ -831,18 +823,21 @@
 #ifndef NO_A
         for (int rep_ = 0; rep_ < ((PROBE_DUP & 1) ? 2 : 1); ++rep_)
         if (IN(pbase)) {
-            pg8::Gemm g{(const char*)XB, (const char*)(WIN + (size_t)layer * NIN * 1024), 1024, 1024, 1024, (long)((const char*)MEMB - (const char*)XB), (long)((const char*)WM - (const char*)(WIN + (size_t)layer * NIN * 1024))};
-            EpiIn E{layer, SS + (size_t)layer * MT, RMEM, Qb, Kb, Vb, GA, Ub, WBb, XQ, GX, MG, MK, MV, out};
+            PHASE_ARGS();
+            bf16_t* const XB = WSP(bf16_t, WS_XB); bf16_t* const WINl = WSP(bf16_t, WS_WIN) + (size_t)layer * NIN * 1024; bf16_t* const MG = WSP(bf16_t, WS_MG); float* const SS = WSP(float, WS_SS);
+            pg8::Gemm g{(const char*)XB, (const char*)WINl, 1024, 1024, 1024, (long)((const char*)WSP(bf16_t, WS_MEMB) - (const char*)XB), (long)((const char*)WSP(bf16_t, WS_WM) - (const char*)WINl)};
+            EpiIn E{layer, SS + (size_t)layer * MT, WSP(float, WS_RMEM), WSP(bf16_t, WS_Q), WSP(bf16_t, WS_K), WSP(bf16_t, WS_V), WSP(bf16_t, WS_GA), WSP(bf16_t, WS_U), WSP(bf16_t, WS_WB), WSP(bf16_t, WS_XQ), WSP(bf16_t, WS_GX), MG, WSP(bf16_t, WS_MK), WSP(bf16_t, WS_MV), out};
             if (bx >= G - NS) {
                 const int si = bx - (G - NS);
                 if (layer > 0) {
-                    { pg8::Gemm gc{(const char*)ABX, (const char*)(WP + (size_t)(layer - 1) * 1024 * 1536), 1536, 1536, 512, 1024, 1024};
+                    bf16_t* const ZB = WSP(bf16_t, WS_ZB);
+                    { pg8::Gemm gc{(const char*)WSP(bf16_t, WS_ABX), (const char*)(WSP(bf16_t, WS_WP) + (size_t)(layer - 1) * 1024 * 1536), 1536, 1536, 512, 1024, 1024};
                       pg8::SchedS Sc{64, si, NS, 4, 3}; EpiBranch Ec{MG, ZB};
                       pg8::gemm_phase<EpiBranch, pg8::SchedS, true, true>(ldsl, gc, Sc, Ec); }
                     s_barrier_n(ctl + CW_SBAR, (unsigned)(NS * (2 * layer - 1)), ctl + CW_BAR + XB_TMO);
-                    { pg8::Gemm gd{(const char*)ZB, (const char*)(WO + (size_t)(layer - 1) * 1024 * 1024), 1024, 1024, 1024, 0, 0};
+                    { pg8::Gemm gd{(const char*)ZB, (const char*)(WSP(bf16_t, WS_WO) + (size_t)(layer - 1) * 1024 * 1024), 1024, 1024, 1024, 0, 0};
                       pg8::SchedS Sd{64, si, NS, 4, 1};
-                      EpiOut Ed{layer == 1 ? x_prompt : nullptr, x_sample, nullptr, XB, XB, SS + (size_t)layer * MT};
+                      EpiOut Ed{layer == 1 ? INF(0) : nullptr, INF(1), nullptr, XB, XB, SS + (size_t)layer * MT};
                       pg8::gemm_phase<EpiOut, pg8::SchedS, true, true>(ldsl, gd, Sd, Ed); }
                     s_barrier_n(ctl + CW_SBAR, (unsigned)(NS * (2 * layer)), ctl + CW_BAR + XB_TMO);
                 }
@@ -850,48 +845,56 @@
                 pg8::gemm_phase<EpiIn, pg8::SchedS, true, true>(ldsl, g, Sa, E);
             } else {
                 pg8::Sched S; S.init(MP, NIN, G - NS, bx, 1, layer == 0 ? 32 : 0);
+                const int nfull = (MP / 256) * (NIN / 256) + (layer == 0 ? 32 : 0) - 7 * (G - NS);
+                if (layer + 1 < DEPTH && bx >= nfull) CONVERT_LAYER_WEIGHTS(layer + 1, (bx - nfull) * NWAVES + wave, (G - NS - nfull) * NWAVES, 0, CV_NOMEM);
                 pg8::gemm_phase<EpiIn, pg8::Sched, true, true>(ldsl, g, S, E);
             }
         }
 #endif
         SEAM(pbase);
+#ifndef NO_B
         for (int rep_ = 0; rep_ < ((PROBE_DUP & 2) ? 2 : 1); ++rep_)
         if (IN(pbase + 1)) {
-            const wattn::Ptrs WPt{Qb, Kb, Vb, CKB, CVB, GA, ABX, attn_sink};
+            PHASE_ARGS();
+            bf16_t* const ABX = WSP(bf16_t, WS_ABX);
 #ifndef NO_W
+            {
+            const wattn::Ptrs WPt{WSP(bf16_t, WS_Q), WSP(bf16_t, WS_K), WSP(bf16_t, WS_V), WSP(bf16_t, WS_CKB), WSP(bf16_t, WS_CVB), WSP(bf16_t, WS_GA), ABX, INF(10)};
             for (int k_ = 0; k_ < 3; ++k_) { const int ui = k_ < 2 ? vcu + k_ * G : (vcu >= 32 && vcu < 48 ? 512 + (vcu - 32) : -1); if (ui < 0 || (k_ < 2 && ui >= 512)) continue;
                 if (ui < 512) { const int g_ = ui & 1, bc = ui >> 1; wattn::unit((char*)lds, WPt, layer, false, bc >> 7, bc & 127, g_); }
                 else { const int s = ui - 512; wattn::unit((char*)lds, WPt, layer, true, s >> 1, 0, s & 1); }
             }
+            }
 #endif
 #ifndef NO_X
+            {
+            bf16_t* const XQ = WSP(bf16_t, WS_XQ); bf16_t* const GX = WSP(bf16_t, WS_GX);
             for (int k_ = 0; k_ < 2; ++k_) { const int ui = k_ == 0 ? vcu : (vcu >= 48 && vcu < 80 ? 256 + (vcu - 48) : -1); if (ui < 0 || (k_ == 0 && ui >= 256)) continue;
-                if (ui < 256) { const int h = ui & 3, rest = ui >> 2, qb = rest & 31, b = rest >> 5; const size_t row0 = (size_t)b * SEQ + (size_t)qb * 256;
-                    xattn::body(XQ + row0 * 512 + h * 128, MK + ((size_t)layer * 512 + b * 256) * 512 + h * 128, MV + ((size_t)layer * 512 + b * 256) * 512 + h * 128,
-                                GX + row0 * 512 + h * 128, ABX + row0 * 1536 + 1024 + h * 128, 8, (char*)lds); }
+                if (ui < 256) { const int h = ui & 3, rest = ui >> 2, qb = rest & 31, b = rest >> 5; const size_t row0 = (size_t)b * SEQ + (size_t)qb * 256; const size_t mo = ((size_t)layer * 512 + b * 256) * 512 + h * 128;
+                    xattn::body(XQ + row0 * 512 + h * 128, WSP(bf16_t, WS_MK) + mo, WSP(bf16_t, WS_MV) + mo, GX + row0 * 512 + h * 128, ABX + row0 * 1536 + 1024 + h * 128, 8, (char*)lds); }
                 else { const int s = ui - 256, h = s & 3, b = s >> 2; const size_t row0 = (size_t)MP + 32 * b; const size_t co = ((size_t)(layer * DECB + b) * 256) * 512 + h * 128;
-                    xattn::body(XQ + row0 * 512 + h * 128, CMK + co, CMV + co, GX + row0 * 512 + h * 128, ABX + row0 * 1536 + 1024 + h * 128, 1, (char*)lds); }
+                    xattn::body(XQ + row0 * 512 + h * 128, WSP(bf16_t, WS_CMK) + co, WSP(bf16_t, WS_CMV) + co, GX + row0 * 512 + h * 128, ABX + row0 * 1536 + 1024 + h * 128, 1, (char*)lds); }
+            }
             }
 #endif
 #ifndef NO_CV
+            {
+            const bf16_t* const Ub = WSP(bf16_t, WS_U); const bf16_t* const WBb = WSP(bf16_t, WS_WB);
             for (int k_ = 0; k_ < 2; ++k_) { const int it = k_ == 0 ? vcu : (vcu >= 80 && vcu < 84 ? 256 + (vcu - 80) : -1); if (it < 0 || (k_ == 0 && it >= 256)) continue;
                 const int ch = lane * 8; const int row0 = it * 64 + wave * 8;
-                const float* cw = conv_w + (size_t)layer * 3 * 512 + ch; const float* cb = conv_b + (size_t)layer * 512 + ch;
+                const float* cw = INF(12) + (size_t)layer * 3 * 512 + ch; const float* cb = INF(13) + (size_t)layer * 512 + ch;
                 float w0[8], w1[8], w2[8], bb_[8], um2[8], um1[8];
 #pragma unroll
                 for (int e = 0; e < 8; ++e) { w0[e] = cw[e]; w1[e] = cw[512 + e]; w2[e] = cw[1024 + e]; bb_[e] = cb[e]; um2[e] = 0.f; um1[e] = 0.f; }
-                if (row0 < MP) { const int pos = row0 & (SEQ - 1);
-                    if (pos >= 2) { const u32x4 a = *(const u32x4*)(Ub + (size_t)(row0 - 2) * 512 + ch), b = *(const u32x4*)(Ub + (size_t)(row0 - 1) * 512 + ch);
-                        um2[0] = bf_lo(a.x); um2[1] = bf_hi(a.x); um2[2] = bf_lo(a.y); um2[3] = bf_hi(a.y); um2[4] = bf_lo(a.z); um2[5] = bf_hi(a.z); um2[6] = bf_lo(a.w); um2[7] = bf_hi(a.w);
-                        um1[0] = bf_lo(b.x); um1[1] = bf_hi(b.x); um1[2] = bf_lo(b.y); um1[3] = bf_hi(b.y); um1[4] = bf_lo(b.z); um1[5] = bf_hi(b.z); um1[6] = bf_lo(b.w); um1[7] = bf_hi(b.w); }
-                } else { const int rs = row0 - MP, t = rs & 31, b = rs >> 5;
-                    if (t >= 2) { const u32x4 a = *(const u32x4*)(Ub + (size_t)(row0 - 2) * 512 + ch), b2 = *(const u32x4*)(Ub + (size_t)(row0 - 1) * 512 + ch);
-                        um2[0] = bf_lo(a.x); um2[1] = bf_hi(a.x); um2[2] = bf_lo(a.y); um2[3] = bf_hi(a.y); um2[4] = bf_lo(a.z); um2[5] = bf_hi(a.z); um2[6] = bf_lo(a.w); um2[7] = bf_hi(a.w);
-                        um1[0] = bf_lo(b2.x); um1[1] = bf_hi(b2.x); um1[2] = bf_lo(b2.y); um1[3] = bf_hi(b2.y); um1[4] = bf_lo(b2.z); um1[5] = bf_hi(b2.z); um1[6] = bf_lo(b2.w); um1[7] = bf_hi(b2.w); }
-                    else { const float* cc = cache_conv + ((size_t)(layer * DECB + b) * 2) * 512 + ch;
-#pragma unroll
-                        for (int e = 0; e < 8; ++e) { um2[e] = cc[e]; um1[e] = cc[512 + e]; } }
-                }
+                bool hist = false; const float* cc = nullptr;
+                if (row0 < MP) { hist = (row0 & (SEQ - 1)) >= 2; }
+                else { const int rs = row0 - MP, t = rs & 31, b = rs >> 5; hist = t >= 2; if (!hist) cc = INF(4) + ((size_t)(layer * DECB + b) * 2) * 512 + ch; }
+                if (hist) { const u32x4 a = *(const u32x4*)(Ub + (size_t)(row0 - 2) * 512 + ch), b = *(const u32x4*)(Ub + (size_t)(row0 - 1) * 512 + ch);
+                    um2[0] = bf_lo(a.x); um2[1] = bf_hi(a.x); um2[2] = bf_lo(a.y); um2[3] = bf_hi(a.y); um2[4] = bf_lo(a.z); um2[5] = bf_hi(a.z); um2[6] = bf_lo(a.w); um2[7] = bf_hi(a.w);
+                    um1[0] = bf_lo(b.x); um1[1] = bf_hi(b.x); um1[2] = bf_lo(b.y); um1[3] = bf_hi(b.y); um1[4] = bf_lo(b.z); um1[5] = bf_hi(b.z); um1[6] = bf_lo(b.w); um1[7] = bf_hi(b.w); }
+                else if (cc) {
+#pragma unroll
+                    for (int e = 0; e < 8; ++e) { um2[e] = cc[e]; um1[e] = cc[512 + e]; } }
 #pragma unroll
                 for (int rr = 0; rr < 8; ++rr) { const size_t row = (size_t)row0 + rr;
                     const u32x4 uu = *(const u32x4*)(Ub + row * 512 + ch), wb = *(const u32x4*)(WBb + row * 512 + ch);
@@ -903,15 +906,18 @@
                     u32x4 w; w.x = cvt_pk_bf16(ov[0], ov[1]); w.y = cvt_pk_bf16(ov[2], ov[3]); w.z = cvt_pk_bf16(ov[4], ov[5]); w.w = cvt_pk_bf16(ov[6], ov[7]);
                     *(u32x4*)(ABX + row * 1536 + 512 + ch) = w; }
             }
-#endif
-        }
+            }
+#endif
+        }
+#endif
         SEAM(pbase + 1);
 #ifndef NO_C
         for (int rep_ = 0; rep_ < ((PROBE_DUP & 4) ? 2 : 1); ++rep_)
         if (IN(pbase + 2)) {
-            pg8::Gemm g{(const char*)ABX, (const char*)(WP + (size_t)layer * 1024 * 1536), 1536, 1536, 512, 1024, 1024};
+            PHASE_ARGS();
+            pg8::Gemm g{(const char*)WSP(bf16_t, WS_ABX), (const char*)(WSP(bf16_t, WS_WP) + (size_t)layer * 1024 * 1536), 1536, 1536, 512, 1024, 1024};
             pg8::Sched S; S.init(MP, 1024, G, bx, 3, 0);
-            EpiBranch E{MG, ZB};
+            EpiBranch E{WSP(bf16_t, WS_MG), WSP(bf16_t, WS_ZB)};
             pg8::gemm_phase<EpiBranch, pg8::Sched, true, true>(ldsl, g, S, E);
         }
 #endif
@@ -919,33 +925,36 @@
 #ifndef NO_D
         for (int rep_ = ((PROBE_DUP & 8) ? 0 : 1); rep_ < 2; ++rep_)
         if (IN(pbase + 3)) {
-            pg8::Gemm g{(const char*)ZB, (const char*)(WO + (size_t)layer * 1024 * 1024), 1024, 1024, 1024, 0, 0};
+            PHASE_ARGS();
+            bf16_t* const XB = WSP(bf16_t, WS_XB);
+            pg8::Gemm g{(const char*)WSP(bf16_t, WS_ZB), (const char*)(WSP(bf16_t, WS_WO) + (size_t)layer * 1024 * 1024), 1024, 1024, 1024, 0, 0};
             pg8::Sched S; S.init(MP, 1024, G, bx, 1, 0);
-            EpiOut E{layer == 0 ? x_prompt : nullptr, x_sample, layer == DEPTH - 1 ? (rep_ ? out : ZF) : nullptr, XB, rep_ ? XB : ABX, SS + (size_t)(rep_ ? layer + 1 : 6) * MT};
+            EpiOut E{layer == 0 ? INF(0) : nullptr, INF(1), layer == DEPTH - 1 ? (rep_ ? out : WSP(float, WS_ZF)) : nullptr, XB, rep_ ? XB : WSP(bf16_t, WS_ABX), WSP(float, WS_SS) + (size_t)(rep_ ? layer + 1 : 6) * MT};
             pg8::gemm_phase<EpiOut, pg8::Sched, true, true>(ldsl, g, S, E);
         }
 #endif
         SEAM(pbase + 3);
     }
     if (IN(N_PHASES - 1)) {
-        const float* ssf = SS + (size_t)DEPTH * MT;
+        PHASE_ARGS();
+        const float* ssf = WSP(float, WS_SS) + (size_t)DEPTH * MT;
         int m0, m1, mstep;
         if (bx >= G - NS) {
-            const int si = bx - (G - NS);
-            { pg8::Gemm gc{(const char*)ABX, (const char*)(WP + (size_t)(DEPTH - 1) * 1024 * 1536), 1536, 1536, 512, 1024, 1024};
-              pg8::SchedS Sc{64, si, NS, 4, 3}; EpiBranch Ec{MG, ZB};
+            const int si = bx - (G - NS); bf16_t* const ZB = WSP(bf16_t, WS_ZB); bf16_t* const XB = WSP(bf16_t, WS_XB);
+            { pg8::Gemm gc{(const char*)WSP(bf16_t, WS_ABX), (const char*)(WSP(bf16_t, WS_WP) + (size_t)(DEPTH - 1) * 1024 * 1536), 1536, 1536, 512, 1024, 1024};
+              pg8::SchedS Sc{64, si, NS, 4, 3}; EpiBranch Ec{WSP(bf16_t, WS_MG), ZB};
               pg8::gemm_phase<EpiBranch, pg8::SchedS, true, true>(ldsl, gc, Sc, Ec); }
             s_barrier_n(ctl + CW_SBAR, (unsigned)(NS * (2 * DEPTH - 1)), ctl + CW_BAR + XB_TMO);
-            { pg8::Gemm gd{(const char*)ZB, (const char*)(WO + (size_t)(DEPTH - 1) * 1024 * 1024), 1024, 1024, 1024, 0, 0};
+            { pg8::Gemm gd{(const char*)ZB, (const char*)(WSP(bf16_t, WS_WO) + (size_t)(DEPTH - 1) * 1024 * 1024), 1024, 1024, 1024, 0, 0};
               pg8::SchedS Sd{64, si, NS, 4, 1};
-              EpiOut Ed{nullptr, nullptr, out, XB, XB, SS + (size_t)DEPTH * MT};
+              EpiOut Ed{nullptr, nullptr, out, XB, XB, WSP(float, WS_SS) + (size_t)DEPTH * MT};
               pg8::gemm_phase<EpiOut, pg8::SchedS, true, true>(ldsl, gd, Sd, Ed); }
             s_barrier_n(ctl + CW_SBAR, (unsigned)(NS * (2 * DEPTH)), ctl + CW_BAR + XB_TMO);
             m0 = MP + si * NWAVES + wave; m1 = MT; mstep = NS * NWAVES;
         } else { m0 = bx * NWAVES + wave; m1 = MP; mstep = (G - NS) * NWAVES; }
         f32x4 gv[4];
 #pragma unroll
-        for (int j = 0; j < 4; ++j) gv[j] = ((const f32x4*)final_g)[lane + 64 * j];
+        for (int j = 0; j < 4; ++j) gv[j] = ((const f32x4*)INF(20))[lane + 64 * j];
         for (int m = m0; m < m1; m += mstep) { const float r = rsqrtf(ssf[m] * (1.0f / 1024.0f) + EPS); f32x4* xr = (f32x4*)(out + (size_t)m * 1024) + lane;
 #pragma unroll
             for (int j = 0; j < 4; ++j) xr[64 * j] = xr[64 * j] * r * gv[j]; }
```

Result: no change. 2.009 ms (-0.8%).
